# Performance work log

Hardware: AMD Instinct MI355X
Metric: run time of the kernel (lower is better)

Reference implementation:

```python
"""Hybrid bidirectional encoder trunk: DEPTH layers of parallel head-group token mixing
(differential attention | multi-head latent attention | windowed GQA with sinks), a
cross-attention into fixed memory tokens, and a SwiGLU FFN, each sub-layer sandwich-normalised.

Inputs:  x (BATCH, SEQ, D_MODEL) f32, mem (BATCH, MEM_LEN, D_MODEL) f32,
         positions (BATCH, SEQ) int32, per-layer parameters stacked on a leading DEPTH axis.
Output:  (BATCH, SEQ, D_MODEL)
"""
import math
import jax, jax.numpy as jnp
from jax import lax
import numpy as np

D_MODEL = 1024
BATCH = 2
SEQ = 16384
DEPTH = 4

MEM_LEN = 256
HEAD_DIM = 64
DIFF_HEADS = 4
DIFF_QK = 32
DIFF_V = 2 * DIFF_QK
MLA_HEADS = 4
MLA_Q_RANK = 256
MLA_KV_RANK = 128
MLA_NOPE = 64
MLA_ROPE = 32
MLA_V = 64
SWA_Q_HEADS = 8
SWA_KV_HEADS = 2
SWA_GROUP = SWA_Q_HEADS // SWA_KV_HEADS
SWA_WINDOW = 128
D_MIX = DIFF_HEADS * DIFF_V + MLA_HEADS * MLA_V + SWA_Q_HEADS * HEAD_DIM
IN_SIZES = [DIFF_HEADS * 2 * DIFF_QK, DIFF_HEADS * 2 * DIFF_QK, DIFF_HEADS * DIFF_V,
            MLA_Q_RANK, MLA_KV_RANK, MLA_ROPE,
            SWA_Q_HEADS * HEAD_DIM, SWA_KV_HEADS * HEAD_DIM, SWA_KV_HEADS * HEAD_DIM]
D_IN = sum(IN_SIZES)
IN_SPLITS = [int(v) for v in np.cumsum(IN_SIZES)[:-1]]
X_HEADS = 4
X_HEAD_DIM = D_MODEL // X_HEADS
D_FF = -(-8 * D_MODEL // (3 * 256)) * 256

N_ALIBI = DIFF_HEADS + SWA_Q_HEADS
QBLK = 128
ROPE_THETA = 10000.0
EPS = 1e-6


def rmsnorm(x, g):
    xf = x.astype(jnp.float32)
    y = xf * lax.rsqrt(jnp.mean(xf * xf, axis=-1, keepdims=True) + EPS)
    return (y * g.astype(jnp.float32)).astype(x.dtype)


def rope(x, pos):
    half = x.shape[-1] // 2
    inv = ROPE_THETA ** (-jnp.arange(half, dtype=jnp.float32) / half)
    ang = pos.astype(jnp.float32)[..., None] * inv
    ang = ang.reshape(ang.shape[:2] + (1,) * (x.ndim - 3) + (half,))
    cos, sin = jnp.cos(ang), jnp.sin(ang)
    xf = x.astype(jnp.float32)
    x1, x2 = xf[..., :half], xf[..., half:]
    return jnp.concatenate([x1 * cos - x2 * sin, x1 * sin + x2 * cos], axis=-1).astype(x.dtype)


def alibi_slopes():
    return 2.0 ** (-8.0 * jnp.arange(1, N_ALIBI + 1, dtype=jnp.float32) / N_ALIBI)


def diff_attention(q, k, v, pos, slopes, lam):
    B, S, H, _ = q.shape
    nblk = S // QBLK
    scale = 1.0 / math.sqrt(DIFF_QK)
    qb = q.reshape(B, nblk, QBLK, H, 2, DIFF_QK).swapaxes(0, 1)
    pb = pos.reshape(B, nblk, QBLK).swapaxes(0, 1)
    k2 = k.reshape(B, S, H, 2, DIFF_QK)

    def one_block(args):
        qi, pi = args
        s = jnp.einsum('bqhmd,bshmd->bmhqs', qi, k2).astype(jnp.float32) * scale
        dist = jnp.abs(pi[:, :, None] - pos[:, None, :]).astype(jnp.float32)
        s = s - slopes[None, None, :, None, None] * dist[:, None, None]
        p = jax.nn.softmax(s, axis=-1)
        a = p[:, 0] - lam * p[:, 1]
        return jnp.einsum('bhqs,bshd->bqhd', a.astype(v.dtype), v)

    out = lax.map(one_block, (qb, pb))
    return out.swapaxes(0, 1).reshape(B, S, H, DIFF_V)


def mla_attention(q, k, v):
    B, S, H, D = q.shape
    nblk = S // QBLK
    scale = 1.0 / math.sqrt(D)
    qb = q.reshape(B, nblk, QBLK, H, D).swapaxes(0, 1)

    def one_block(qi):
        s = jnp.einsum('bqhd,bshd->bhqs', qi, k).astype(jnp.float32) * scale
        p = jax.nn.softmax(s, axis=-1)
        return jnp.einsum('bhqs,bshd->bqhd', p.astype(v.dtype), v)

    out = lax.map(one_block, qb)
    return out.swapaxes(0, 1).reshape(B, S, H * MLA_V)


def swa_attention(q, k, v, pos, slopes, sinks):
    B, S = q.shape[:2]
    W = SWA_WINDOW
    nblk = S // W
    scale = 1.0 / math.sqrt(HEAD_DIM)

    def band(t):
        pad = [(0, 0), (W, W)] + [(0, 0)] * (t.ndim - 2)
        tp = jnp.pad(t, pad).reshape((t.shape[0], nblk + 2, W) + t.shape[2:])
        return jnp.concatenate([tp[:, :-2], tp[:, 1:-1], tp[:, 2:]], axis=2)

    kb, vb, pkb = band(k), band(v), band(pos)
    valid = band(jnp.ones((1, S), dtype=bool))
    qg = q.reshape(B, nblk, W, SWA_KV_HEADS, SWA_GROUP, HEAD_DIM)
    s = jnp.einsum('bnqkgd,bnskd->bnkgqs', qg, kb).astype(jnp.float32) * scale
    pq = pos.reshape(B, nblk, W)
    dist = jnp.abs(pq[..., :, None] - pkb[..., None, :]).astype(jnp.float32)
    s = s - slopes.reshape(SWA_KV_HEADS, SWA_GROUP)[:, :, None, None] * dist[:, :, None, None]
    offs = jnp.arange(3 * W)[None, :] - W - jnp.arange(W)[:, None]
    mask = (jnp.abs(offs) <= W)[None, None] & valid[:, :, None, :]
    s = jnp.where(mask[:, :, None, None], s, jnp.finfo(jnp.float32).min)
    sink = sinks.astype(jnp.float32).reshape(SWA_KV_HEADS, SWA_GROUP)[:, :, None, None]
    m = jnp.maximum(jnp.max(s, axis=-1, keepdims=True), sink)
    e = jnp.exp(s - m)
    p = e / (jnp.sum(e, axis=-1, keepdims=True) + jnp.exp(sink - m))
    o = jnp.einsum('bnkgqs,bnskd->bnqkgd', p.astype(v.dtype), vb)
    return o.reshape(B, S, SWA_Q_HEADS * HEAD_DIM)


def cross_attention(h, mem_n, w_q, w_kv, w_o):
    B, S, _ = h.shape
    M = mem_n.shape[1]
    q = (h @ w_q).reshape(B, S, X_HEADS, X_HEAD_DIM)
    k, v = jnp.split(mem_n @ w_kv, 2, axis=-1)
    k = k.reshape(B, M, X_HEADS, X_HEAD_DIM)
    v = v.reshape(B, M, X_HEADS, X_HEAD_DIM)
    s = jnp.einsum('bqhd,bmhd->bhqm', q, k).astype(jnp.float32) / math.sqrt(X_HEAD_DIM)
    p = jax.nn.softmax(s, axis=-1)
    o = jnp.einsum('bhqm,bmhd->bqhd', p.astype(v.dtype), v).reshape(B, S, D_MODEL)
    return o @ w_o


def setup_inputs(seed: int = 0) -> dict:
    key = jax.random.key(seed)
    ks = jax.random.split(key, 32)
    f32 = jnp.float32

    def w(k, shape, fan_in):
        return jax.random.normal(k, shape, f32) * fan_in ** -0.5

    def gain(k, shape):
        return 1.0 + 0.02 * jax.random.normal(k, shape, f32)

    offset = jax.random.randint(ks[2], (BATCH, 1), 0, 1024, dtype=jnp.int32)
    positions = offset + jnp.arange(SEQ, dtype=jnp.int32)[None, :]
    return {
        "x": jax.random.normal(ks[0], (BATCH, SEQ, D_MODEL), f32),
        "mem": jax.random.normal(ks[1], (BATCH, MEM_LEN, D_MODEL), f32),
        "positions": positions,
        "g_mix_pre": gain(ks[3], (DEPTH, D_MODEL)),
        "g_mix_post": gain(ks[4], (DEPTH, D_MODEL)),
        "w_in": w(ks[5], (DEPTH, D_MODEL, D_IN), D_MODEL),
        "diff_lambda": 0.1 * jax.random.normal(ks[6], (DEPTH, 4, DIFF_QK), f32),
        "diff_head_g": gain(ks[7], (DEPTH, DIFF_V)),
        "mla_q_norm_g": gain(ks[8], (DEPTH, MLA_Q_RANK)),
        "mla_w_q_up": w(ks[9], (DEPTH, MLA_Q_RANK, MLA_HEADS * (MLA_NOPE + MLA_ROPE)), MLA_Q_RANK),
        "mla_kv_norm_g": gain(ks[10], (DEPTH, MLA_KV_RANK)),
        "mla_w_kv_up": w(ks[11], (DEPTH, MLA_KV_RANK, MLA_HEADS * (MLA_NOPE + MLA_V)), MLA_KV_RANK),
        "swa_sinks": 0.5 * jax.random.normal(ks[12], (DEPTH, SWA_Q_HEADS), f32),
        "w_out": w(ks[13], (DEPTH, D_MIX, D_MODEL), D_MIX),
        "g_x_pre": gain(ks[14], (DEPTH, D_MODEL)),
        "g_x_mem": gain(ks[15], (DEPTH, D_MODEL)),
        "g_x_post": gain(ks[16], (DEPTH, D_MODEL)),
        "w_xq": w(ks[17], (DEPTH, D_MODEL, D_MODEL), D_MODEL),
        "w_xkv": w(ks[18], (DEPTH, D_MODEL, 2 * D_MODEL), D_MODEL),
        "w_xo": w(ks[19], (DEPTH, D_MODEL, D_MODEL), D_MODEL),
        "g_ffn_pre": gain(ks[20], (DEPTH, D_MODEL)),
        "g_ffn_post": gain(ks[21], (DEPTH, D_MODEL)),
        "w_ffn_in": w(ks[22], (DEPTH, D_MODEL, 2 * D_FF), D_MODEL),
        "w_ffn_out": w(ks[23], (DEPTH, D_FF, D_MODEL), D_FF),
    }


def reference(x, mem, positions, g_mix_pre, g_mix_post, w_in, diff_lambda, diff_head_g,
              mla_q_norm_g, mla_w_q_up, mla_kv_norm_g, mla_w_kv_up, swa_sinks, w_out,
              g_x_pre, g_x_mem, g_x_post, w_xq, w_xkv, w_xo,
              g_ffn_pre, g_ffn_post, w_ffn_in, w_ffn_out):
    B, S, _ = x.shape
    slopes = alibi_slopes()
    swa_slopes = slopes[:SWA_Q_HEADS]
    diff_slopes = slopes[SWA_Q_HEADS:]

    for l in range(DEPTH):
        h = rmsnorm(x, g_mix_pre[l])
        (a_q, a_k, a_v, b_cq, b_ckv, b_kr, c_q, c_k, c_v) = jnp.split(h @ w_in[l], IN_SPLITS, axis=-1)

        lam_init = 0.8 - 0.6 * math.exp(-0.3 * l)
        lp = diff_lambda[l].astype(jnp.float32)
        lam = jnp.exp(jnp.sum(lp[0] * lp[1])) - jnp.exp(jnp.sum(lp[2] * lp[3])) + lam_init
        o_a = diff_attention(a_q.reshape(B, S, DIFF_HEADS, 2 * DIFF_QK),
                             a_k.reshape(B, S, DIFF_HEADS, 2 * DIFF_QK),
                             a_v.reshape(B, S, DIFF_HEADS, DIFF_V),
                             positions, diff_slopes, lam)
        o_a = (rmsnorm(o_a, diff_head_g[l]) * (1.0 - lam_init)).reshape(B, S, DIFF_HEADS * DIFF_V)

        qb = (rmsnorm(b_cq, mla_q_norm_g[l]) @ mla_w_q_up[l]).reshape(B, S, MLA_HEADS, MLA_NOPE + MLA_ROPE)
        qb = jnp.concatenate([qb[..., :MLA_NOPE], rope(qb[..., MLA_NOPE:], positions)], axis=-1)
        kvb = (rmsnorm(b_ckv, mla_kv_norm_g[l]) @ mla_w_kv_up[l]).reshape(B, S, MLA_HEADS, MLA_NOPE + MLA_V)
        k_rope = jnp.broadcast_to(rope(b_kr, positions)[:, :, None, :], (B, S, MLA_HEADS, MLA_ROPE))
        kb = jnp.concatenate([kvb[..., :MLA_NOPE], k_rope], axis=-1)
        o_b = mla_attention(qb, kb, kvb[..., MLA_NOPE:])

        o_c = swa_attention(c_q.reshape(B, S, SWA_Q_HEADS, HEAD_DIM),
                            c_k.reshape(B, S, SWA_KV_HEADS, HEAD_DIM),
                            c_v.reshape(B, S, SWA_KV_HEADS, HEAD_DIM),
                            positions, swa_slopes, swa_sinks[l])

        mix = jnp.concatenate([o_a, o_b, o_c], axis=-1) @ w_out[l]
        x = x + rmsnorm(mix, g_mix_post[l])

        xo = cross_attention(rmsnorm(x, g_x_pre[l]), rmsnorm(mem, g_x_mem[l]), w_xq[l], w_xkv[l], w_xo[l])
        x = x + rmsnorm(xo, g_x_post[l])

        gate, up = jnp.split(rmsnorm(x, g_ffn_pre[l]) @ w_ffn_in[l], 2, axis=-1)
        f = (jax.nn.silu(gate) * up) @ w_ffn_out[l]
        x = x + rmsnorm(f, g_ffn_post[l])

    return x
```

## Files before the change

kernel.hip:

```cpp
#include <hip/hip_runtime.h>
#include <hip/hip_cooperative_groups.h>
#include <stdint.h>
#include <stdio.h>
namespace cg = cooperative_groups;

#ifndef SINGLE_LAUNCH
#define SINGLE_LAUNCH 0
#endif

#ifndef ATT_SEL
#define ATT_SEL 7
#endif
#define DI __device__ __forceinline__
typedef unsigned short bf16_t;
typedef __attribute__((ext_vector_type(8))) short bf16x8;
typedef __attribute__((ext_vector_type(16))) float f32x16;
typedef __bf16 bf16x2_t __attribute__((ext_vector_type(2)));
typedef float f32x2_t __attribute__((ext_vector_type(2)));
typedef uint32_t u32x4 __attribute__((ext_vector_type(4)));

constexpr int SEQ = 16384, NTOK = 32768, DM = 1024, DFF = 2816, DIN = 1952, DEPTH = 4;
constexpr float LOG2E = 1.4426950408889634f;
constexpr float EPSN = 1e-6f;
constexpr int NTHREADS = 256;
constexpr int SMEM_BYTES = 73728;

constexpr size_t MiB = 1ull << 20;
constexpr size_t OFF_W = 0, OFF_H = 33 * MiB, OFF_Y = 97 * MiB, OFF_BIG = 225 * MiB, OFF_SM = 417 * MiB;
constexpr size_t WO_IN = 0;
constexpr size_t WO_QUP = WO_IN + 2048 * 1024;
constexpr size_t WO_KVUP = WO_QUP + 384 * 256;
constexpr size_t WO_OUT = WO_KVUP + 512 * 128;
constexpr size_t WO_XQ = WO_OUT + 1024 * 1024;
constexpr size_t WO_XKV = WO_XQ + 1024 * 1024;
constexpr size_t WO_XO = WO_XKV + 2048 * 1024;
constexpr size_t WO_FI = WO_XO + 1024 * 1024;
constexpr size_t WO_FO = WO_FI + 5632 * 1024;

struct Params {
  const float* x_in; const float* mem; const int* pos;
  const float* g_mix_pre; const float* g_mix_post; const float* w_in; const float* diff_lambda; const float* diff_head_g;
  const float* mla_q_norm_g; const float* mla_w_q_up; const float* mla_kv_norm_g; const float* mla_w_kv_up;
  const float* swa_sinks; const float* w_out; const float* g_x_pre; const float* g_x_mem; const float* g_x_post;
  const float* w_xq; const float* w_xkv; const float* w_xo; const float* g_ffn_pre; const float* g_ffn_post;
  const float* w_ffn_in; const float* w_ffn_out;
  float* xres;
  char* ws;
  int phase_begin, phase_end, pad0, pad1;
};

DI uint32_t pack2(float a, float b) { f32x2_t v = {a, b}; bf16x2_t r = __builtin_convertvector(v, bf16x2_t); return __builtin_bit_cast(uint32_t, r); }
DI bf16_t tobf(float a) { return (bf16_t)(pack2(a, 0.f) & 0xffffu); }
DI float frombf(uint32_t v) { return __uint_as_float(v << 16); }
DI f32x16 mfma32(bf16x8 a, bf16x8 b, f32x16 c) { return __builtin_amdgcn_mfma_f32_32x32x16_bf16(a, b, c, 0, 0, 0); }
DI int opaque_tid() { int t = threadIdx.x; asm volatile("" : "+v"(t)); return t; }
DI float fexp2(float x) { return __builtin_amdgcn_exp2f(x); }
DI float wave_sum(float v) {
#pragma unroll
  for (int o = 32; o >= 1; o >>= 1) v += __shfl_xor(v, o);
  return v;
}
DI float rope_inv(int i) { return exp2f(-(float)i * 0.8304820237218406f); }
DI void sincos_red(float ang, float& s, float& c) {
  double a = (double)ang;
  double k = rint(a * 0.15915494309189535);
  float r = (float)(a - k * 6.283185307179586);
  s = sinf(r); c = cosf(r);
}
DI void store_vt(bf16_t* rowbase, int tok32, int g, int h, float v0, float v1, float v2, float v3) {
  int pos = tok32 + 16 * (g >> 1) + 8 * h + 4 * (g & 1);
  uint2 u; u.x = pack2(v0, v1); u.y = pack2(v2, v3);
  *(uint2*)(rowbase + pos) = u;
}

DI void convert_weights(const Params& p, int l, char* smem) {
  const int tid = opaque_tid();
  bf16_t* W = (bf16_t*)(p.ws + OFF_W);
  float* tile = (float*)smem;
  for (int t = blockIdx.x; t < 7840; t += gridDim.x) {
    const float* src; int K, N, lt, mode = 0; bf16_t* dst;
    if (t < 976)       { src = p.w_in + (size_t)l * 1024 * 1952;      K = 1024; N = 1952; dst = W + WO_IN;   lt = t; }
    else if (t < 1024) { src = p.mla_w_q_up + (size_t)l * 256 * 384;  K = 256;  N = 384;  dst = W + WO_QUP;  lt = t - 976; }
    else if (t < 1056) { src = p.mla_w_kv_up + (size_t)l * 128 * 512; K = 128;  N = 512;  dst = W + WO_KVUP; lt = t - 1024; }
    else if (t < 1568) { src = p.w_out + (size_t)l * 1024 * 1024;     K = 1024; N = 1024; dst = W + WO_OUT;  lt = t - 1056; }
    else if (t < 2080) { src = p.w_xq + (size_t)l * 1024 * 1024;      K = 1024; N = 1024; dst = W + WO_XQ;   lt = t - 1568; }
    else if (t < 3104) { src = p.w_xkv + (size_t)l * 1024 * 2048;     K = 1024; N = 2048; dst = W + WO_XKV;  lt = t - 2080; }
    else if (t < 3616) { src = p.w_xo + (size_t)l * 1024 * 1024;      K = 1024; N = 1024; dst = W + WO_XO;   lt = t - 3104; }
    else if (t < 6432) { src = p.w_ffn_in + (size_t)l * 1024 * 5632;  K = 1024; N = 5632; dst = W + WO_FI;   lt = t - 3616; mode = 1; }
    else               { src = p.w_ffn_out + (size_t)l * 2816 * 1024; K = 2816; N = 1024; dst = W + WO_FO;   lt = t - 6432; }
    const int nNt = N >> 5;
    const int k0 = (lt / nNt) * 64, n0 = (lt % nNt) * 32;
#pragma unroll
    for (int it = 0; it < 8; ++it) {
      int i = it * 8 + (tid >> 5), j = tid & 31;
      tile[i * 33 + j] = src[(size_t)(k0 + i) * N + n0 + j];
    }
    __syncthreads();
#pragma unroll
    for (int it = 0; it < 4; ++it) {
      int jn = it * 8 + (tid >> 5), kp = tid & 31;
      float a = tile[(2 * kp) * 33 + jn], b = tile[(2 * kp + 1) * 33 + jn];
      int n = n0 + jn, drow = n;
      if (mode == 1) drow = (n < DFF) ? ((n >> 5) * 64 + (n & 31)) : ((((n - DFF) >> 5) * 64) + 32 + ((n - DFF) & 31));
      *(uint32_t*)(dst + (size_t)drow * K + k0 + 2 * kp) = pack2(a, b);
    }
    __syncthreads();
  }
  uint32_t* padp = (uint32_t*)(W + WO_IN + (size_t)1952 * 1024);
  for (int i = blockIdx.x * NTHREADS + tid; i < 49152; i += gridDim.x * NTHREADS) padp[i] = 0u;
}

template <bool RES, bool NORM2>
DI void row_op(const float* xsrc, const float* Yrow, const float* gpost, float* xdst, const float* gnext, bf16_t* Hout, int lane) {
  float4 xv[4];
#pragma unroll
  for (int j = 0; j < 4; ++j) xv[j] = *(const float4*)(xsrc + j * 256 + lane * 4);
  if (RES) {
    float4 yv[4]; float ss = 0.f;
#pragma unroll
    for (int j = 0; j < 4; ++j) { yv[j] = *(const float4*)(Yrow + j * 256 + lane * 4); ss += yv[j].x * yv[j].x + yv[j].y * yv[j].y + yv[j].z * yv[j].z + yv[j].w * yv[j].w; }
    ss = wave_sum(ss);
    float rs = rsqrtf(ss * (1.f / 1024.f) + EPSN);
#pragma unroll
    for (int j = 0; j < 4; ++j) {
      float4 g = *(const float4*)(gpost + j * 256 + lane * 4);
      xv[j].x += yv[j].x * rs * g.x; xv[j].y += yv[j].y * rs * g.y; xv[j].z += yv[j].z * rs * g.z; xv[j].w += yv[j].w * rs * g.w;
      *(float4*)(xdst + j * 256 + lane * 4) = xv[j];
    }
  }
  if (NORM2) {
    float ss = 0.f;
#pragma unroll
    for (int j = 0; j < 4; ++j) ss += xv[j].x * xv[j].x + xv[j].y * xv[j].y + xv[j].z * xv[j].z + xv[j].w * xv[j].w;
    ss = wave_sum(ss);
    float rs = rsqrtf(ss * (1.f / 1024.f) + EPSN);
#pragma unroll
    for (int j = 0; j < 4; ++j) {
      float4 g = *(const float4*)(gnext + j * 256 + lane * 4);
      uint2 u; u.x = pack2(xv[j].x * rs * g.x, xv[j].y * rs * g.y); u.y = pack2(xv[j].z * rs * g.z, xv[j].w * rs * g.w);
      *(uint2*)(Hout + j * 256 + lane * 4) = u;
    }
  }
}

enum { EPI_F32 = 0, EPI_PROJ, EPI_XKV, EPI_QUP, EPI_KVUP, EPI_XQ, EPI_SWIGLU };

template <int EPI>
DI void gemm_epilogue(const Params& p, const f32x16 (&acc)[2][2], int m0, int n0, int wm, int wn, int l31, int h) {
  bf16_t* PROJ = (bf16_t*)(p.ws + OFF_BIG);
#pragma unroll
  for (int i = 0; i < 2; ++i) {
    const int rb = m0 + wm * 64 + i * 32;
#pragma unroll
    for (int jn = 0; jn < 2; ++jn) {
      const int cb = n0 + wn * 64 + jn * 32;
      const int col = cb + l31;
      if (EPI == EPI_F32) {
        float* Y = (float*)(p.ws + OFF_Y);
#pragma unroll
        for (int r = 0; r < 16; ++r) { int row = rb + 8 * (r >> 2) + 4 * h + (r & 3); Y[(size_t)row * 1024 + col] = acc[i][jn][r]; }
      } else if (EPI == EPI_XQ) {
        const float sc = LOG2E * 0.0625f;
#pragma unroll
        for (int r = 0; r < 16; ++r) { int row = rb + 8 * (r >> 2) + 4 * h + (r & 3); PROJ[(size_t)row * 1024 + col] = tobf(acc[i][jn][r] * sc); }
      } else if (EPI == EPI_PROJ) {
        if (cb >= DIN) continue;
        if (cb >= 512 && cb < 768) {
          bf16_t* VtA = (bf16_t*)(p.ws + OFF_Y + 72 * MiB);
          int c2 = col - 512; int b = rb / SEQ, tok32 = rb % SEQ;
          bf16_t* rowp = VtA + ((size_t)(b * 4 + (c2 >> 6)) * 64 + (c2 & 63)) * SEQ;
#pragma unroll
          for (int g = 0; g < 4; ++g) store_vt(rowp, tok32, g, h, acc[i][jn][4 * g], acc[i][jn][4 * g + 1], acc[i][jn][4 * g + 2], acc[i][jn][4 * g + 3]);
        } else if (cb >= 1824) {
          bf16_t* VtC = (bf16_t*)(p.ws + OFF_Y + 104 * MiB);
          int c2 = col - 1824; int b = rb / SEQ, tok32 = rb % SEQ;
          bf16_t* rowp = VtC + ((size_t)(b * 2 + (c2 >> 6)) * 64 + (c2 & 63)) * SEQ;
#pragma unroll
          for (int g = 0; g < 4; ++g) store_vt(rowp, tok32, g, h, acc[i][jn][4 * g], acc[i][jn][4 * g + 1], acc[i][jn][4 * g + 2], acc[i][jn][4 * g + 3]);
        } else {
          float sc = 1.f;
          if (cb < 256) sc = LOG2E * 0.17677669529663687f;
          else if (cb >= 1184 && cb < 1696) sc = LOG2E * 0.125f;
#pragma unroll
          for (int r = 0; r < 16; ++r) { int row = rb + 8 * (r >> 2) + 4 * h + (r & 3); PROJ[(size_t)row * 2048 + col] = tobf(acc[i][jn][r] * sc); }
        }
      } else if (EPI == EPI_XKV) {
        if (cb < 1024) {
          bf16_t* KX = (bf16_t*)(p.ws + OFF_SM + 1 * MiB);
#pragma unroll
          for (int r = 0; r < 16; ++r) { int row = rb + 8 * (r >> 2) + 4 * h + (r & 3); KX[(size_t)row * 1024 + col] = tobf(acc[i][jn][r]); }
        } else {
          bf16_t* VtX = (bf16_t*)(p.ws + OFF_SM + 2 * MiB);
          int c2 = col - 1024; int b = rb >> 8, tok32 = rb & 255;
          bf16_t* rowp = VtX + ((size_t)(b * 4 + (c2 >> 8)) * 256 + (c2 & 255)) * 256;
#pragma unroll
          for (int g = 0; g < 4; ++g) store_vt(rowp, tok32, g, h, acc[i][jn][4 * g], acc[i][jn][4 * g + 1], acc[i][jn][4 * g + 2], acc[i][jn][4 * g + 3]);
        }
      } else if (EPI == EPI_QUP) {
        bf16_t* QB = (bf16_t*)(p.ws + OFF_Y + 24 * MiB);
        const float sc = LOG2E * 0.10206207261596575f;
        const bool ropeblk = (cb % 96) == 64;
        const float inv = rope_inv(l31 & 15);
#pragma unroll
        for (int r = 0; r < 16; ++r) {
          int row = rb + 8 * (r >> 2) + 4 * h + (r & 3);
          float v = acc[i][jn][r] * sc;
          if (ropeblk) {
            float other = __shfl_xor(v, 16);
            float ang = (float)p.pos[row] * inv;
            float s, c; sincos_red(ang, s, c);
            v = (l31 < 16) ? (v * c - other * s) : (other * s + v * c);
          }
          QB[(size_t)row * 384 + col] = tobf(v);
        }
      } else if (EPI == EPI_KVUP) {
        int head = cb >> 7, within = cb & 127;
        if (within < 64) {
          bf16_t* KB = (bf16_t*)(p.ws + OFF_Y + 48 * MiB);
#pragma unroll
          for (int r = 0; r < 16; ++r) { int row = rb + 8 * (r >> 2) + 4 * h + (r & 3); KB[(size_t)row * 384 + head * 96 + within + l31] = tobf(acc[i][jn][r]); }
        } else {
          bf16_t* VtB = (bf16_t*)(p.ws + OFF_Y + 88 * MiB);
          int dv = within - 64 + l31; int b = rb / SEQ, tok32 = rb % SEQ;
          bf16_t* rowp = VtB + ((size_t)(b * 4 + head) * 64 + dv) * SEQ;
#pragma unroll
          for (int g = 0; g < 4; ++g) store_vt(rowp, tok32, g, h, acc[i][jn][4 * g], acc[i][jn][4 * g + 1], acc[i][jn][4 * g + 2], acc[i][jn][4 * g + 3]);
        }
      } else if (EPI == EPI_SWIGLU) {
        if (jn == 0) {
          bf16_t* F = (bf16_t*)(p.ws + OFF_BIG);
          const int oc = ((n0 + wn * 64) >> 1) + l31;
#pragma unroll
          for (int r = 0; r < 16; ++r) {
            int row = rb + 8 * (r >> 2) + 4 * h + (r & 3);
            float g = acc[i][0][r], u = acc[i][1][r];
            float sg = g / (1.f + fexp2(-g * LOG2E));
            F[(size_t)row * DFF + oc] = tobf(sg * u);
          }
        }
      }
    }
  }
}

template <int EPI>
DI void gemm_phase(const Params& p, char* smem, const bf16_t* A, int lda, const bf16_t* Wt, int K, int nM, int nN, int xcdmap) {
  const int tid = opaque_tid(), lane = tid & 63, w = tid >> 6, l31 = lane & 31, h = lane >> 5;
  const int wm = w >> 1, wn = w & 1;
  bf16_t* sm = (bf16_t*)smem;
  constexpr int LDSROW = 72;
  constexpr int BUFE = 256 * LDSROW;
  const int nk = K >> 6;
  int total, start, step;
  const int xcd = blockIdx.x & 7;
  if (xcdmap) { total = (nM >> 3) * nN; start = blockIdx.x >> 3; step = gridDim.x >> 3; }
  else { total = nM * nN; start = blockIdx.x; step = gridDim.x; }
  for (int j = start; j < total; j += step) {
    int mt, nt;
    if (xcdmap) { int g = j / (8 * nN), r = j % (8 * nN); nt = r >> 3; mt = xcd * (nM >> 3) + g * 8 + (r & 7); }
    else { mt = j / nN; nt = j % nN; }
    const int m0 = mt * 128, n0 = nt * 128;
    const bf16_t* Ag = A + (size_t)m0 * lda;
    const bf16_t* Bg = Wt + (size_t)n0 * K;
    f32x16 acc[2][2];
#pragma unroll
    for (int i = 0; i < 2; ++i)
#pragma unroll
      for (int jn = 0; jn < 2; ++jn)
#pragma unroll
        for (int r = 0; r < 16; ++r) acc[i][jn][r] = 0.f;
    u32x4 ra[4], rb[4];
#pragma unroll
    for (int i = 0; i < 4; ++i) {
      int c = tid + 256 * i, row = c >> 3, ch = c & 7;
      ra[i] = *(const u32x4*)(Ag + (size_t)row * lda + ch * 8);
      rb[i] = *(const u32x4*)(Bg + (size_t)row * K + ch * 8);
    }
#pragma unroll
    for (int i = 0; i < 4; ++i) {
      int c = tid + 256 * i, row = c >> 3, ch = c & 7;
      *(u32x4*)(sm + row * LDSROW + ch * 8) = ra[i];
      *(u32x4*)(sm + (128 + row) * LDSROW + ch * 8) = rb[i];
    }
    __syncthreads();
    for (int kt = 0; kt < nk; ++kt) {
      const bool more = (kt + 1 < nk);
      if (more) {
#pragma unroll
        for (int i = 0; i < 4; ++i) {
          int c = tid + 256 * i, row = c >> 3, ch = c & 7;
          ra[i] = *(const u32x4*)(Ag + (size_t)row * lda + (kt + 1) * 64 + ch * 8);
          rb[i] = *(const u32x4*)(Bg + (size_t)row * K + (kt + 1) * 64 + ch * 8);
        }
      }
      const bf16_t* As = sm + (kt & 1) * BUFE;
      const bf16_t* Bs = As + 128 * LDSROW;
#pragma unroll
      for (int ks = 0; ks < 4; ++ks) {
        bf16x8 a0 = *(const bf16x8*)(As + (wm * 64 + l31) * LDSROW + ks * 16 + 8 * h);
        bf16x8 a1 = *(const bf16x8*)(As + (wm * 64 + 32 + l31) * LDSROW + ks * 16 + 8 * h);
        bf16x8 b0 = *(const bf16x8*)(Bs + (wn * 64 + l31) * LDSROW + ks * 16 + 8 * h);
        bf16x8 b1 = *(const bf16x8*)(Bs + (wn * 64 + 32 + l31) * LDSROW + ks * 16 + 8 * h);
        acc[0][0] = mfma32(a0, b0, acc[0][0]);
        acc[0][1] = mfma32(a0, b1, acc[0][1]);
        acc[1][0] = mfma32(a1, b0, acc[1][0]);
        acc[1][1] = mfma32(a1, b1, acc[1][1]);
      }
      if (more) {
        bf16_t* dsm = sm + ((kt + 1) & 1) * BUFE;
#pragma unroll
        for (int i = 0; i < 4; ++i) {
          int c = tid + 256 * i, row = c >> 3, ch = c & 7;
          *(u32x4*)(dsm + row * LDSROW + ch * 8) = ra[i];
          *(u32x4*)(dsm + (128 + row) * LDSROW + ch * 8) = rb[i];
        }
      }
      __syncthreads();
    }
    gemm_epilogue<EPI>(p, acc, m0, n0, wm, wn, l31, h);
  }
}

template <int DQK, int NMAP, int DV, int KIND, bool PREFETCH>
DI void attn_unit(char* smem, const bf16_t* Qp, int ldq, const bf16_t* Kp, int ldk, const bf16_t* Vt, int ldv,
                                       int kt0, int kt1, const int* posq, const int* posk, float slope2, float sink2, int q0idx,
                                       float lam, const float* headg, float outscale, bf16_t* Op, int ldo) {
  constexpr int KROW = NMAP * DQK + 8, VROW = 72;
  constexpr int KBYTES = 64 * KROW * 2, VBYTES = DV * VROW * 2, BUFBYTES = KBYTES + VBYTES + 256;
  constexpr int CH = NMAP * DQK / 8, KCH = CH / 4, VCH = DV / 32;
  constexpr int NKS = DQK / 16, NDB = DV / 32;
  const int tid = opaque_tid(), lane = tid & 63, w = tid >> 6, l31 = lane & 31, h = lane >> 5;

  bf16x8 qf[NMAP][NKS];
  {
    const bf16_t* qrow = Qp + (size_t)(32 * w + l31) * ldq;
#pragma unroll
    for (int m = 0; m < NMAP; ++m)
#pragma unroll
      for (int ks = 0; ks < NKS; ++ks) qf[m][ks] = *(const bf16x8*)(qrow + m * DQK + ks * 16 + 8 * h);
  }
  float pq = 0.f;
  if (KIND == 0 || KIND == 2) pq = (float)posq[32 * w + l31];
  const int qidx = q0idx + 32 * w + l31;

  f32x16 O[NMAP][NDB];
  float mrun[NMAP], lrun[NMAP];
#pragma unroll
  for (int m = 0; m < NMAP; ++m) {
#pragma unroll
    for (int db = 0; db < NDB; ++db)
#pragma unroll
      for (int r = 0; r < 16; ++r) O[m][db][r] = 0.f;
    if (KIND == 2) { mrun[m] = sink2; lrun[m] = (h == 0) ? 1.f : 0.f; }
    else { mrun[m] = -1e30f; lrun[m] = 0.f; }
  }

  u32x4 kreg[KCH], vreg[VCH]; float pkreg = 0.f;
#define LOAD_REGS(kt_) do { \
    _Pragma("unroll") for (int i_ = 0; i_ < KCH; ++i_) { int c_ = tid + 256 * i_, row_ = c_ / CH, ch_ = c_ % CH; kreg[i_] = *(const u32x4*)(Kp + (size_t)((kt_) * 64 + row_) * ldk + ch_ * 8); } \
    _Pragma("unroll") for (int i_ = 0; i_ < VCH; ++i_) { int c_ = tid + 256 * i_, row_ = c_ >> 3, ch_ = c_ & 7; vreg[i_] = *(const u32x4*)(Vt + (size_t)row_ * ldv + (kt_) * 64 + ch_ * 8); } \
    if (KIND == 0 || KIND == 2) { pkreg = (float)posk[(kt_) * 64 + (tid & 63)]; } } while (0)
#define COPY_TILE(kt_) do { \
    bf16_t* Ks_ = (bf16_t*)smem; bf16_t* Vs_ = (bf16_t*)(smem + KBYTES); \
    _Pragma("unroll") for (int i0_ = 0; i0_ < KCH; i0_ += 4) { \
      u32x4 t_[4]; \
      _Pragma("unroll") for (int i_ = 0; i_ < 4; ++i_) if (i0_ + i_ < KCH) { int c_ = tid + 256 * (i0_ + i_), row_ = c_ / CH, ch_ = c_ % CH; t_[i_] = *(const u32x4*)(Kp + (size_t)((kt_) * 64 + row_) * ldk + ch_ * 8); } \
      _Pragma("unroll") for (int i_ = 0; i_ < 4; ++i_) if (i0_ + i_ < KCH) { int c_ = tid + 256 * (i0_ + i_), row_ = c_ / CH, ch_ = c_ % CH; *(u32x4*)(Ks_ + row_ * KROW + ch_ * 8) = t_[i_]; } \
      __builtin_amdgcn_sched_barrier(0); } \
    _Pragma("unroll") for (int i_ = 0; i_ < VCH; ++i_) { int c_ = tid + 256 * i_, row_ = c_ >> 3, ch_ = c_ & 7; u32x4 t_ = *(const u32x4*)(Vt + (size_t)row_ * ldv + (kt_) * 64 + ch_ * 8); *(u32x4*)(Vs_ + row_ * VROW + ch_ * 8) = t_; } \
    } while (0)
#define STORE_REGS(buf_) do { \
    char* base_ = smem + (buf_) * BUFBYTES; \
    bf16_t* Ks_ = (bf16_t*)base_; bf16_t* Vs_ = (bf16_t*)(base_ + KBYTES); float* Ps_ = (float*)(base_ + KBYTES + VBYTES); \
    _Pragma("unroll") for (int i_ = 0; i_ < KCH; ++i_) { int c_ = tid + 256 * i_, row_ = c_ / CH, ch_ = c_ % CH; *(u32x4*)(Ks_ + row_ * KROW + ch_ * 8) = kreg[i_]; } \
    _Pragma("unroll") for (int i_ = 0; i_ < VCH; ++i_) { int c_ = tid + 256 * i_, row_ = c_ >> 3, ch_ = c_ & 7; *(u32x4*)(Vs_ + row_ * VROW + ch_ * 8) = vreg[i_]; } \
    if (KIND == 0 || KIND == 2) { if (tid < 64) Ps_[tid] = pkreg; } } while (0)

  __syncthreads();
  if (PREFETCH) { LOAD_REGS(kt0); STORE_REGS(0); } else { COPY_TILE(kt0); }
  __syncthreads();

#pragma unroll 1
  for (int kt = kt0; kt < kt1; ++kt) {
    const int cur = PREFETCH ? ((kt - kt0) & 1) : 0;
    const bool more = (kt + 1 < kt1);
    if (PREFETCH && more) LOAD_REGS(kt + 1);
    {
      const char* base = smem + cur * BUFBYTES;
      const bf16_t* Ks = (const bf16_t*)base; const bf16_t* Vs = (const bf16_t*)(base + KBYTES); const float* Ps = (const float*)(base + KBYTES + VBYTES);
#pragma unroll
      for (int m = 0; m < NMAP; ++m) {
        f32x16 S[2];
#pragma unroll
        for (int mb = 0; mb < 2; ++mb)
#pragma unroll
          for (int r = 0; r < 16; ++r) S[mb][r] = 0.f;
#pragma unroll
        for (int ks = 0; ks < NKS; ++ks) {
          bf16x8 a0 = *(const bf16x8*)(Ks + (l31) * KROW + m * DQK + ks * 16 + 8 * h);
          bf16x8 a1 = *(const bf16x8*)(Ks + (32 + l31) * KROW + m * DQK + ks * 16 + 8 * h);
          S[0] = mfma32(a0, qf[m][ks], S[0]);
          S[1] = mfma32(a1, qf[m][ks], S[1]);
          if ((ks & 1) == 1) __builtin_amdgcn_sched_barrier(0);
        }
        if (KIND == 0 || KIND == 2) {
#pragma unroll
          for (int mb = 0; mb < 2; ++mb)
#pragma unroll
            for (int g = 0; g < 4; ++g) {
              float4 pk4 = *(const float4*)(Ps + mb * 32 + 8 * g + 4 * h);
#pragma unroll
              for (int i = 0; i < 4; ++i) {
                const float pkv = (i == 0) ? pk4.x : (i == 1) ? pk4.y : (i == 2) ? pk4.z : pk4.w;
                float s = S[mb][4 * g + i] - slope2 * fabsf(pq - pkv);
                if (KIND == 2) {
                  int kidx = kt * 64 + mb * 32 + 8 * g + 4 * h + i;
                  int dd = kidx - qidx; dd = dd < 0 ? -dd : dd;
                  if (dd > 128) s = -1e30f;
                }
                S[mb][4 * g + i] = s;
              }
            }
        }
        __builtin_amdgcn_sched_barrier(0);
        float mx = S[0][0];
#pragma unroll
        for (int mb = 0; mb < 2; ++mb)
#pragma unroll
          for (int r = 0; r < 16; ++r) mx = fmaxf(mx, S[mb][r]);
        mx = fmaxf(mx, __shfl_xor(mx, 32));
        const float mnew = fmaxf(mrun[m], mx);
        const float alpha = fexp2(mrun[m] - mnew);
        mrun[m] = mnew;
        float rs = 0.f;
#pragma unroll
        for (int mb = 0; mb < 2; ++mb)
#pragma unroll
          for (int r = 0; r < 16; ++r) { float pv = fexp2(S[mb][r] - mnew); S[mb][r] = pv; rs += pv; }
        lrun[m] = lrun[m] * alpha + rs;
#pragma unroll
        for (int db = 0; db < NDB; ++db)
#pragma unroll
          for (int r = 0; r < 16; ++r) O[m][db][r] *= alpha;
        bf16x8 pf[4];
#pragma unroll
        for (int mb = 0; mb < 2; ++mb)
#pragma unroll
          for (int s = 0; s < 2; ++s) {
            u32x4 u;
            u[0] = pack2(S[mb][8 * s + 0], S[mb][8 * s + 1]); u[1] = pack2(S[mb][8 * s + 2], S[mb][8 * s + 3]);
            u[2] = pack2(S[mb][8 * s + 4], S[mb][8 * s + 5]); u[3] = pack2(S[mb][8 * s + 6], S[mb][8 * s + 7]);
            pf[mb * 2 + s] = __builtin_bit_cast(bf16x8, u);
          }
#pragma unroll
        for (int db = 0; db < NDB; ++db) {
#pragma unroll
          for (int kk = 0; kk < 4; ++kk) {
            bf16x8 a = *(const bf16x8*)(Vs + (db * 32 + l31) * VROW + kk * 16 + 8 * h);
            O[m][db] = mfma32(a, pf[kk], O[m][db]);
          }
          __builtin_amdgcn_sched_barrier(0);
        }
      }
    }
    if (PREFETCH) {
      if (more) STORE_REGS(cur ^ 1);
      __syncthreads();
    } else {
      __syncthreads();
      if (more) { COPY_TILE(kt + 1); __syncthreads(); }
    }
  }

  float inv[NMAP];
#pragma unroll
  for (int m = 0; m < NMAP; ++m) { float lt = lrun[m] + __shfl_xor(lrun[m], 32); inv[m] = 1.f / lt; }
  bf16_t* orow = Op + (size_t)(32 * w + l31) * ldo;
  if (KIND == 0) {
    float ss = 0.f;
#pragma unroll
    for (int db = 0; db < NDB; ++db)
#pragma unroll
      for (int r = 0; r < 16; ++r) {
        float o = O[0][db][r] * inv[0] - lam * (O[NMAP - 1][db][r] * inv[NMAP - 1]);
        O[0][db][r] = o; ss += o * o;
      }
    ss += __shfl_xor(ss, 32);
    const float rs = rsqrtf(ss * (1.f / 64.f) + EPSN) * outscale;
#pragma unroll
    for (int db = 0; db < NDB; ++db)
#pragma unroll
      for (int g = 0; g < 4; ++g) {
        int dv = db * 32 + 8 * g + 4 * h;
        float4 gg = *(const float4*)(headg + dv);
        uint2 u; u.x = pack2(O[0][db][4 * g] * rs * gg.x, O[0][db][4 * g + 1] * rs * gg.y);
        u.y = pack2(O[0][db][4 * g + 2] * rs * gg.z, O[0][db][4 * g + 3] * rs * gg.w);
        *(uint2*)(orow + dv) = u;
      }
  } else {
#pragma unroll
    for (int db = 0; db < NDB; ++db)
#pragma unroll
      for (int g = 0; g < 4; ++g) {
        int dv = db * 32 + 8 * g + 4 * h;
        uint2 u; u.x = pack2(O[0][db][4 * g] * inv[0], O[0][db][4 * g + 1] * inv[0]);
        u.y = pack2(O[0][db][4 * g + 2] * inv[0], O[0][db][4 * g + 3] * inv[0]);
        *(uint2*)(orow + dv) = u;
      }
  }
}

#undef LOAD_REGS
#undef COPY_TILE
#undef STORE_REGS
DI void phase_rows_init_or_res3(const Params& p, int l, bool init, char* smem) {
  const int tid_ = opaque_tid(); const int lane = tid_ & 63, w = tid_ >> 6;
  bf16_t* H = (bf16_t*)(p.ws + OFF_H);
  const float* Y = (const float*)(p.ws + OFF_Y);
  const int nl = init ? 0 : l + 1;
  for (int row = blockIdx.x * 4 + w; row < NTOK; row += gridDim.x * 4) {
    size_t ro = (size_t)row * 1024;
    if (init) row_op<false, true>(p.x_in + ro, nullptr, nullptr, nullptr, p.g_mix_pre, H + ro, lane);
    else if (l < DEPTH - 1) row_op<true, true>(p.xres + ro, Y + ro, p.g_ffn_post + l * 1024, p.xres + ro, p.g_mix_pre + (l + 1) * 1024, H + ro, lane);
    else row_op<true, false>(p.xres + ro, Y + ro, p.g_ffn_post + l * 1024, p.xres + ro, nullptr, nullptr, lane);
  }
  if (nl < DEPTH) {
    bf16_t* MEMN = (bf16_t*)(p.ws + OFF_SM);
    for (int row = blockIdx.x * 4 + w; row < 512; row += gridDim.x * 4) {
      size_t ro = (size_t)row * 1024;
      row_op<false, true>(p.mem + ro, nullptr, nullptr, nullptr, p.g_x_mem + nl * 1024, MEMN + ro, lane);
    }
    convert_weights(p, nl, smem);
  }
}

DI void phase_rows_res(const Params& p, const float* xsrc, const float* gpost, const float* gnext) {
  const int tid_ = opaque_tid(); const int lane = tid_ & 63, w = tid_ >> 6;
  bf16_t* H = (bf16_t*)(p.ws + OFF_H);
  const float* Y = (const float*)(p.ws + OFF_Y);
  for (int row = blockIdx.x * 4 + w; row < NTOK; row += gridDim.x * 4) {
    size_t ro = (size_t)row * 1024;
    row_op<true, true>(xsrc + ro, Y + ro, gpost, p.xres + ro, gnext, H + ro, lane);
  }
}

DI void phase_rows_mla(const Params& p, int l) {
  const int tid_ = opaque_tid(); const int lane = tid_ & 63, w = tid_ >> 6;
  const bf16_t* PROJ = (const bf16_t*)(p.ws + OFF_BIG);
  bf16_t* MLAN = (bf16_t*)(p.ws + OFF_Y);
  bf16_t* KB = (bf16_t*)(p.ws + OFF_Y + 48 * MiB);
  const float* gq = p.mla_q_norm_g + l * 256;
  const float* gkv = p.mla_kv_norm_g + l * 128;
  for (int row = blockIdx.x * 4 + w; row < NTOK; row += gridDim.x * 4) {
    const bf16_t* pr = PROJ + (size_t)row * 2048;
    uint2 cq = *(const uint2*)(pr + 768 + lane * 4);
    uint32_t ckv = *(const uint32_t*)(pr + 1024 + lane * 2);
    float q0 = frombf(cq.x & 0xffffu), q1 = frombf(cq.x >> 16), q2 = frombf(cq.y & 0xffffu), q3 = frombf(cq.y >> 16);
    float k0 = frombf(ckv & 0xffffu), k1 = frombf(ckv >> 16);
    float ssq = wave_sum(q0 * q0 + q1 * q1 + q2 * q2 + q3 * q3);
    float ssk = wave_sum(k0 * k0 + k1 * k1);
    float rq = rsqrtf(ssq * (1.f / 256.f) + EPSN), rk = rsqrtf(ssk * (1.f / 128.f) + EPSN);
    float4 g4 = *(const float4*)(gq + lane * 4);
    float2 g2 = *(const float2*)(gkv + lane * 2);
    uint2 u; u.x = pack2(q0 * rq * g4.x, q1 * rq * g4.y); u.y = pack2(q2 * rq * g4.z, q3 * rq * g4.w);
    *(uint2*)(MLAN + (size_t)row * 384 + lane * 4) = u;
    *(uint32_t*)(MLAN + (size_t)row * 384 + 256 + lane * 2) = pack2(k0 * rk * g2.x, k1 * rk * g2.y);
    if (lane < 16) {
      float x1 = frombf(pr[1152 + lane]), x2 = frombf(pr[1152 + 16 + lane]);
      float ang = (float)p.pos[row] * rope_inv(lane);
      float s, c; sincos_red(ang, s, c);
      bf16_t o1 = tobf(x1 * c - x2 * s), o2 = tobf(x1 * s + x2 * c);
      bf16_t* kb = KB + (size_t)row * 384;
#pragma unroll
      for (int hd = 0; hd < 4; ++hd) { kb[hd * 96 + 64 + lane] = o1; kb[hd * 96 + 80 + lane] = o2; }
    }
  }
}

DI void phase_attn(const Params& p, int l, char* smem) {
  const int xcd = blockIdx.x & 7, slot = blockIdx.x >> 3, nslots = gridDim.x >> 3;
  const bf16_t* PROJ = (const bf16_t*)(p.ws + OFF_BIG);
  bf16_t* MIX = (bf16_t*)(p.ws + OFF_BIG + 128 * MiB);
  const bf16_t* QB = (const bf16_t*)(p.ws + OFF_Y + 24 * MiB);
  const bf16_t* KB = (const bf16_t*)(p.ws + OFF_Y + 48 * MiB);
  const bf16_t* VtA = (const bf16_t*)(p.ws + OFF_Y + 72 * MiB);
  const bf16_t* VtB = (const bf16_t*)(p.ws + OFF_Y + 88 * MiB);
  const bf16_t* VtC = (const bf16_t*)(p.ws + OFF_Y + 104 * MiB);
  const float* lp = p.diff_lambda + l * 128;
  float d0 = 0.f, d1 = 0.f;
  for (int i = 0; i < 32; ++i) { d0 += lp[i] * lp[32 + i]; d1 += lp[64 + i] * lp[96 + i]; }
  const float lam_init = 0.8f - 0.6f * expf(-0.3f * (float)l);
  const float lam = expf(d0) - expf(d1) + lam_init;
  const int b = xcd >> 2, head = xcd & 3;
  if (ATT_SEL & 1) {
    const float slope2 = exp2f(-8.f * (float)(9 + head) / 12.f) * LOG2E;
    for (int qb = slot; qb < 128; qb += nslots) {
      const size_t t0 = (size_t)b * SEQ + qb * 128;
      attn_unit<32, 2, 64, 0, true>(smem, PROJ + t0 * 2048 + head * 64, 2048, PROJ + (size_t)b * SEQ * 2048 + 256 + head * 64, 2048,
                                    VtA + (size_t)(b * 4 + head) * 64 * SEQ, SEQ, 0, SEQ / 64, p.pos + t0, p.pos + (size_t)b * SEQ, slope2, 0.f, qb * 128,
                                    lam, p.diff_head_g + l * 64, 1.f - lam_init, MIX + t0 * 1024 + head * 64, 1024);
    }
  }
  if (ATT_SEL & 2) for (int qb = slot; qb < 128; qb += nslots) {
    const size_t t0 = (size_t)b * SEQ + qb * 128;
    attn_unit<96, 1, 64, 1, true>(smem, QB + t0 * 384 + head * 96, 384, KB + (size_t)b * SEQ * 384 + head * 96, 384,
                                  VtB + (size_t)(b * 4 + head) * 64 * SEQ, SEQ, 0, SEQ / 64, nullptr, nullptr, 0.f, 0.f, qb * 128,
                                  0.f, nullptr, 1.f, MIX + t0 * 1024 + 256 + head * 64, 1024);
  }
  if (ATT_SEL & 4) for (int j = slot; j < 256; j += nslots) {
    const int hq = (xcd & 3) * 2 + (j >> 7), qb = j & 127, kvh = hq >> 2;
    const size_t t0 = (size_t)b * SEQ + qb * 128;
    const float slope2 = exp2f(-8.f * (float)(hq + 1) / 12.f) * LOG2E;
    const float sink2 = p.swa_sinks[l * 8 + hq] * LOG2E;
    int kt0 = 2 * qb - 2, kt1 = 2 * qb + 4;
    if (kt0 < 0) kt0 = 0;
    if (kt1 > SEQ / 64) kt1 = SEQ / 64;
    attn_unit<64, 1, 64, 2, true>(smem, PROJ + t0 * 2048 + 1184 + hq * 64, 2048, PROJ + (size_t)b * SEQ * 2048 + 1696 + kvh * 64, 2048,
                                  VtC + (size_t)(b * 2 + kvh) * 64 * SEQ, SEQ, kt0, kt1, p.pos + t0, p.pos + (size_t)b * SEQ, slope2, sink2, qb * 128,
                                  0.f, nullptr, 1.f, MIX + t0 * 1024 + 512 + hq * 64, 1024);
  }
}

DI void phase_xattn(const Params& p, char* smem) {
  const int xcd = blockIdx.x & 7, slot = blockIdx.x >> 3, nslots = gridDim.x >> 3;
  const bf16_t* QX = (const bf16_t*)(p.ws + OFF_BIG);
  bf16_t* OX = (bf16_t*)(p.ws + OFF_BIG + 64 * MiB);
  const bf16_t* KX = (const bf16_t*)(p.ws + OFF_SM + 1 * MiB);
  const bf16_t* VtX = (const bf16_t*)(p.ws + OFF_SM + 2 * MiB);
  const int b = xcd >> 2, head = xcd & 3;
  for (int j = slot; j < 512; j += nslots) {
    const int dvh = j >> 7, qb = j & 127;
    const size_t t0 = (size_t)b * SEQ + qb * 128;
    attn_unit<256, 1, 64, 3, false>(smem, QX + t0 * 1024 + head * 256, 1024, KX + (size_t)b * 256 * 1024 + head * 256, 1024,
                                     VtX + ((size_t)(b * 4 + head) * 256 + dvh * 64) * 256, 256, 0, 4, nullptr, nullptr, 0.f, 0.f, 0,
                                     0.f, nullptr, 1.f, OX + t0 * 1024 + head * 256 + dvh * 64, 1024);
  }
}

DI void run_phase(const Params& p, int ph, char* smem) {
  bf16_t* W = (bf16_t*)(p.ws + OFF_W);
  bf16_t* H = (bf16_t*)(p.ws + OFF_H);
  bf16_t* BIG = (bf16_t*)(p.ws + OFF_BIG);
  if (ph == 0) { phase_rows_init_or_res3(p, 0, true, smem); return; }
  const int l = (ph - 1) / 13, s = (ph - 1) % 13;
  switch (s) {
    case 0:
      gemm_phase<EPI_PROJ>(p, smem, H, 1024, W + WO_IN, 1024, 256, 16, 1);
      gemm_phase<EPI_XKV>(p, smem, (const bf16_t*)(p.ws + OFF_SM), 1024, W + WO_XKV, 1024, 4, 16, 0);
      break;
    case 1: phase_rows_mla(p, l); break;
    case 2:
      gemm_phase<EPI_QUP>(p, smem, (const bf16_t*)(p.ws + OFF_Y), 384, W + WO_QUP, 256, 256, 3, 1);
      gemm_phase<EPI_KVUP>(p, smem, (const bf16_t*)(p.ws + OFF_Y) + 256, 384, W + WO_KVUP, 128, 256, 4, 1);
      break;
    case 3: phase_attn(p, l, smem); break;
    case 4: gemm_phase<EPI_F32>(p, smem, BIG + (size_t)64 * MiB, 1024, W + WO_OUT, 1024, 256, 8, 1); break;
    case 5: phase_rows_res(p, l == 0 ? p.x_in : p.xres, p.g_mix_post + l * 1024, p.g_x_pre + l * 1024); break;
    case 6: gemm_phase<EPI_XQ>(p, smem, H, 1024, W + WO_XQ, 1024, 256, 8, 1); break;
    case 7: phase_xattn(p, smem); break;
    case 8: gemm_phase<EPI_F32>(p, smem, BIG + (size_t)32 * MiB, 1024, W + WO_XO, 1024, 256, 8, 1); break;
    case 9: phase_rows_res(p, p.xres, p.g_x_post + l * 1024, p.g_ffn_pre + l * 1024); break;
    case 10: gemm_phase<EPI_SWIGLU>(p, smem, H, 1024, W + WO_FI, 1024, 256, 44, 1); break;
    case 11: gemm_phase<EPI_F32>(p, smem, BIG, DFF, W + WO_FO, DFF, 256, 8, 1); break;
    case 12: phase_rows_init_or_res3(p, l, false, smem); break;
  }
}

constexpr int NPHASES = 1 + 13 * DEPTH;

__global__ void __launch_bounds__(NTHREADS, 2) fwd_megakernel(Params p) {
  __shared__ __attribute__((aligned(16))) char smem[SMEM_BYTES];
  cg::grid_group grid = cg::this_grid();
  for (int ph = p.phase_begin; ph < p.phase_end; ++ph) {
    run_phase(p, ph, smem);
    if (ph + 1 < p.phase_end) grid.sync();
  }
}

extern "C" void kernel_launch(void* const* d_in, const int* in_sizes, int n_in, void* d_out, int out_size, void* d_ws, size_t ws_size,
                              hipStream_t stream) {
  static int grid_blocks = 0;
  if (!grid_blocks) {
    int dev = 0, cus = 0, per_cu = 0;
    hipGetDevice(&dev);
    hipDeviceGetAttribute(&cus, hipDeviceAttributeMultiprocessorCount, dev);
    hipOccupancyMaxActiveBlocksPerMultiprocessor(&per_cu, fwd_megakernel, NTHREADS, 0);
    if (per_cu > 2) per_cu = 2;
    if (per_cu < 1) per_cu = 1;
    grid_blocks = cus * per_cu;
    grid_blocks &= ~7;
  }
  Params p{};
  p.x_in = (const float*)d_in[0]; p.mem = (const float*)d_in[1]; p.pos = (const int*)d_in[2];
  p.g_mix_pre = (const float*)d_in[3]; p.g_mix_post = (const float*)d_in[4]; p.w_in = (const float*)d_in[5];
  p.diff_lambda = (const float*)d_in[6]; p.diff_head_g = (const float*)d_in[7]; p.mla_q_norm_g = (const float*)d_in[8];
  p.mla_w_q_up = (const float*)d_in[9]; p.mla_kv_norm_g = (const float*)d_in[10]; p.mla_w_kv_up = (const float*)d_in[11];
  p.swa_sinks = (const float*)d_in[12]; p.w_out = (const float*)d_in[13]; p.g_x_pre = (const float*)d_in[14];
  p.g_x_mem = (const float*)d_in[15]; p.g_x_post = (const float*)d_in[16]; p.w_xq = (const float*)d_in[17];
  p.w_xkv = (const float*)d_in[18]; p.w_xo = (const float*)d_in[19]; p.g_ffn_pre = (const float*)d_in[20];
  p.g_ffn_post = (const float*)d_in[21]; p.w_ffn_in = (const float*)d_in[22]; p.w_ffn_out = (const float*)d_in[23];
  p.xres = (float*)d_out; p.ws = (char*)d_ws;
#if SINGLE_LAUNCH
  p.phase_begin = 0; p.phase_end = NPHASES;
  void* args[] = {&p};
  hipError_t e = hipLaunchCooperativeKernel((void*)fwd_megakernel, dim3(grid_blocks), dim3(NTHREADS), args, 0, stream);
  if (e != hipSuccess) fprintf(stderr, "cooperative launch failed: %s (grid %d)\n", hipGetErrorString(e), grid_blocks);
#else
  for (int ph = 0; ph < NPHASES; ++ph) {
    p.phase_begin = ph; p.phase_end = ph + 1;
    fwd_megakernel<<<dim3(grid_blocks), dim3(NTHREADS), 0, stream>>>(p);
  }
#endif
}
```

Measured before the change: 19.39 ms.

## Switch to single cooperative launch with XCD-hierarchical barrier and retuned GEMMs

Makes the default a single cooperative megakernel launch and replaces most grid.sync calls with a custom two-level barrier: per-XCD counters, then a top-level counter, with spin timeouts. It also adds a wider-N GEMM variant with XCD-aware tile assignment and double-buffered K prefetch, stores f32 GEMM outputs as bf16, and uses nontemporal loads and stores in the row ops. Weight conversion is vectorised, and attention units gain a retry path that reruns failed units. These changes aim to cut launch and barrier overhead and memory traffic, at the cost of bf16 rounding of intermediate outputs and reliance on spin barriers and co-residency.

After: 15.73 ms. 1.23x faster.

```diff
diff --git a/kernel.hip b/kernel.hip
--- a/kernel.hip
+++ b/kernel.hip
@@ -5,9 +5,12 @@
 namespace cg = cooperative_groups;
 
 #ifndef SINGLE_LAUNCH
-#define SINGLE_LAUNCH 0
+#define SINGLE_LAUNCH 1
 #endif
 
+#ifndef PROBE_DUP
+#define PROBE_DUP 0
+#endif
 #ifndef ATT_SEL
 #define ATT_SEL 7
 #endif
@@ -18,6 +21,8 @@
 typedef __bf16 bf16x2_t __attribute__((ext_vector_type(2)));
 typedef float f32x2_t __attribute__((ext_vector_type(2)));
 typedef uint32_t u32x4 __attribute__((ext_vector_type(4)));
+typedef uint32_t u32x2 __attribute__((ext_vector_type(2)));
+typedef float f32x4 __attribute__((ext_vector_type(4)));
 
 constexpr int SEQ = 16384, NTOK = 32768, DM = 1024, DFF = 2816, DIN = 1952, DEPTH = 4;
 constexpr float LOG2E = 1.4426950408889634f;
@@ -26,7 +31,7 @@
 constexpr int SMEM_BYTES = 73728;
 
 constexpr size_t MiB = 1ull << 20;
-constexpr size_t OFF_W = 0, OFF_H = 33 * MiB, OFF_Y = 97 * MiB, OFF_BIG = 225 * MiB, OFF_SM = 417 * MiB;
+constexpr size_t OFF_W = 0, OFF_H = 33 * MiB, OFF_Y = 97 * MiB, OFF_BIG = 225 * MiB, OFF_SM = 417 * MiB, OFF_BAR = 421 * MiB;
 constexpr size_t WO_IN = 0;
 constexpr size_t WO_QUP = WO_IN + 2048 * 1024;
 constexpr size_t WO_KVUP = WO_QUP + 384 * 256;
@@ -60,6 +65,10 @@
   for (int o = 32; o >= 1; o >>= 1) v += __shfl_xor(v, o);
   return v;
 }
+DI float half_max(float v) {
+  auto r = __builtin_amdgcn_permlane32_swap(__float_as_uint(v), __float_as_uint(v), false, false);
+  return fmaxf(__uint_as_float(r[0]), __uint_as_float(r[1]));
+}
 DI float rope_inv(int i) { return exp2f(-(float)i * 0.8304820237218406f); }
 DI void sincos_red(float ang, float& s, float& c) {
   double a = (double)ang;
@@ -71,6 +80,69 @@
   int pos = tok32 + 16 * (g >> 1) + 8 * h + 4 * (g & 1);
   uint2 u; u.x = pack2(v0, v1); u.y = pack2(v2, v3);
   *(uint2*)(rowbase + pos) = u;
+}
+
+
+#define XB_TMO      128
+#define XB_XCNT(j)  (256  + 64 * (j))
+#define XB_XSUB(j)  (1280 + 64 * (j))
+#define XB_XGEN(j)  (2304 + 64 * (j))
+#define XB_TOP      3328
+#define XB_TOPGEN   3392
+#define XCD_BAR_WORDS 3456
+#define XB_SPIN_CAP (1u << 22)
+#define LAS __attribute__((address_space(3)))
+DI unsigned xb_ld(unsigned* p)              { return __hip_atomic_load(p, __ATOMIC_RELAXED, __HIP_MEMORY_SCOPE_AGENT); }
+DI unsigned xb_add(unsigned* p, unsigned v) { return __hip_atomic_fetch_add(p, v, __ATOMIC_RELAXED, __HIP_MEMORY_SCOPE_AGENT); }
+DI unsigned xb_xcc_id() { return (unsigned)__builtin_amdgcn_s_getreg((3 << 11) | 20) & 0xFu; }
+#define XB_SPIN(cond, bar) do { unsigned _sp = 0; while (cond) { __builtin_amdgcn_s_sleep(1); \
+    if ((++_sp & 255u) == 0u) { if (xb_ld(&(bar)[XB_TMO])) break; if (_sp > XB_SPIN_CAP) { atomicAdd(&(bar)[XB_TMO], 1u); break; } } } } while (0)
+struct XcdBarrier { unsigned* bar; unsigned x; volatile LAS unsigned* st; };
+DI XcdBarrier xcd_barrier_post(unsigned* bar, volatile LAS unsigned* st) {
+  XcdBarrier b; b.bar = bar; b.x = xb_xcc_id(); b.st = st;
+  if (threadIdx.x == 0) (void)xb_add(&bar[XB_XCNT(b.x)], 1u);
+  return b;
+}
+DI void xcd_barrier_complete(unsigned* bar, unsigned x, unsigned& nloc, unsigned& nx) {
+  const unsigned G = gridDim.x * gridDim.y * gridDim.z;
+  unsigned sum, cnt, mine, sp = 0u;
+  for (;;) {
+    sum = 0u; cnt = 0u; mine = 0u;
+#pragma unroll
+    for (unsigned j = 0; j < 16; ++j) { const unsigned c = xb_ld(&bar[XB_XCNT(j)]); sum += c; cnt += (c > 0u) ? 1u : 0u; mine = (j == x) ? c : mine; }
+    if (sum == G) break;
+    __builtin_amdgcn_s_sleep(1);
+    if ((++sp & 255u) == 0u) { if (xb_ld(&bar[XB_TMO])) break; if (sp > XB_SPIN_CAP) { atomicAdd(&bar[XB_TMO], 1u); break; } }
+  }
+  nloc = mine > 0u ? mine : 1u; nx = cnt > 0u ? cnt : 1u;
+}
+DI void xcd_barrier(const XcdBarrier& b) {
+  asm volatile("s_waitcnt vmcnt(0)" ::: "memory");
+  __syncthreads();
+  if (threadIdx.x == 0) {
+    unsigned* bar = b.bar;
+    __builtin_amdgcn_s_waitcnt(0);
+    unsigned nloc = b.st[0], nx = b.st[1];
+    if (nloc == 0u) { xcd_barrier_complete(bar, b.x, nloc, nx); b.st[0] = nloc; b.st[1] = nx; }
+    const unsigned old = xb_add(&bar[XB_XSUB(b.x)], 1u);
+    const unsigned gen = old / nloc;
+    if (old + 1u == (gen + 1u) * nloc) {
+      __builtin_amdgcn_fence(__ATOMIC_RELEASE, "agent");
+      asm volatile("s_waitcnt vmcnt(0)" ::: "memory");
+      const unsigned og = xb_add(&bar[XB_TOP], 1u);
+      const unsigned tg = og / nx;
+      if (og + 1u == (tg + 1u) * nx) xb_add(&bar[XB_TOPGEN], 1u);
+      else XB_SPIN(xb_ld(&bar[XB_TOPGEN]) == tg, bar);
+      __builtin_amdgcn_fence(__ATOMIC_ACQUIRE, "agent");
+      xb_add(&bar[XB_XGEN(b.x)], 1u);
+      asm volatile("s_waitcnt vmcnt(0)" ::: "memory");
+    } else {
+      XB_SPIN(xb_ld(&bar[XB_XGEN(b.x)]) == gen, bar);
+      __builtin_amdgcn_fence(__ATOMIC_ACQUIRE, "agent");
+      asm volatile("s_waitcnt vmcnt(0)" ::: "memory");
+    }
+  }
+  __syncthreads();
 }
 
 DI void convert_weights(const Params& p, int l, char* smem) {
@@ -91,18 +163,22 @@
     const int nNt = N >> 5;
     const int k0 = (lt / nNt) * 64, n0 = (lt % nNt) * 32;
 #pragma unroll
-    for (int it = 0; it < 8; ++it) {
-      int i = it * 8 + (tid >> 5), j = tid & 31;
-      tile[i * 33 + j] = src[(size_t)(k0 + i) * N + n0 + j];
+    for (int it = 0; it < 2; ++it) {
+      const int c = tid + 256 * it, i = c >> 3, j4 = (c & 7) * 4;
+      const float4 v = *(const float4*)(src + (size_t)(k0 + i) * N + n0 + j4);
+      tile[i * 33 + j4] = v.x; tile[i * 33 + j4 + 1] = v.y; tile[i * 33 + j4 + 2] = v.z; tile[i * 33 + j4 + 3] = v.w;
     }
     __syncthreads();
-#pragma unroll
-    for (int it = 0; it < 4; ++it) {
-      int jn = it * 8 + (tid >> 5), kp = tid & 31;
-      float a = tile[(2 * kp) * 33 + jn], b = tile[(2 * kp + 1) * 33 + jn];
+    {
+      const int jn = tid & 31, kg = (tid >> 5) * 8;
+      u32x4 o;
+      o[0] = pack2(tile[(kg + 0) * 33 + jn], tile[(kg + 1) * 33 + jn]);
+      o[1] = pack2(tile[(kg + 2) * 33 + jn], tile[(kg + 3) * 33 + jn]);
+      o[2] = pack2(tile[(kg + 4) * 33 + jn], tile[(kg + 5) * 33 + jn]);
+      o[3] = pack2(tile[(kg + 6) * 33 + jn], tile[(kg + 7) * 33 + jn]);
       int n = n0 + jn, drow = n;
       if (mode == 1) drow = (n < DFF) ? ((n >> 5) * 64 + (n & 31)) : ((((n - DFF) >> 5) * 64) + 32 + ((n - DFF) & 31));
-      *(uint32_t*)(dst + (size_t)drow * K + k0 + 2 * kp) = pack2(a, b);
+      *(u32x4*)(dst + (size_t)drow * K + k0 + kg) = o;
     }
     __syncthreads();
   }
@@ -111,21 +187,25 @@
 }
 
 template <bool RES, bool NORM2>
-DI void row_op(const float* xsrc, const float* Yrow, const float* gpost, float* xdst, const float* gnext, bf16_t* Hout, int lane) {
+DI void row_op(const float* xsrc, const bf16_t* Yrow, const float* gpost, float* xdst, const float* gnext, bf16_t* Hout, int lane) {
   float4 xv[4];
 #pragma unroll
-  for (int j = 0; j < 4; ++j) xv[j] = *(const float4*)(xsrc + j * 256 + lane * 4);
+  for (int j = 0; j < 4; ++j) { const f32x4 t_ = __builtin_nontemporal_load((const f32x4*)(xsrc + j * 256 + lane * 4)); xv[j].x = t_[0]; xv[j].y = t_[1]; xv[j].z = t_[2]; xv[j].w = t_[3]; }
   if (RES) {
     float4 yv[4]; float ss = 0.f;
 #pragma unroll
-    for (int j = 0; j < 4; ++j) { yv[j] = *(const float4*)(Yrow + j * 256 + lane * 4); ss += yv[j].x * yv[j].x + yv[j].y * yv[j].y + yv[j].z * yv[j].z + yv[j].w * yv[j].w; }
+    for (int j = 0; j < 4; ++j) {
+      const u32x2 yt_ = __builtin_nontemporal_load((const u32x2*)(Yrow + j * 256 + lane * 4)); uint2 yu; yu.x = yt_[0]; yu.y = yt_[1];
+      yv[j].x = frombf(yu.x & 0xffffu); yv[j].y = frombf(yu.x >> 16); yv[j].z = frombf(yu.y & 0xffffu); yv[j].w = frombf(yu.y >> 16);
+      ss += yv[j].x * yv[j].x + yv[j].y * yv[j].y + yv[j].z * yv[j].z + yv[j].w * yv[j].w;
+    }
     ss = wave_sum(ss);
     float rs = rsqrtf(ss * (1.f / 1024.f) + EPSN);
 #pragma unroll
     for (int j = 0; j < 4; ++j) {
       float4 g = *(const float4*)(gpost + j * 256 + lane * 4);
       xv[j].x += yv[j].x * rs * g.x; xv[j].y += yv[j].y * rs * g.y; xv[j].z += yv[j].z * rs * g.z; xv[j].w += yv[j].w * rs * g.w;
-      *(float4*)(xdst + j * 256 + lane * 4) = xv[j];
+      { f32x4 t_; t_[0] = xv[j].x; t_[1] = xv[j].y; t_[2] = xv[j].z; t_[3] = xv[j].w; __builtin_nontemporal_store(t_, (f32x4*)(xdst + j * 256 + lane * 4)); }
     }
   }
   if (NORM2) {
@@ -145,20 +225,20 @@
 
 enum { EPI_F32 = 0, EPI_PROJ, EPI_XKV, EPI_QUP, EPI_KVUP, EPI_XQ, EPI_SWIGLU };
 
-template <int EPI>
-DI void gemm_epilogue(const Params& p, const f32x16 (&acc)[2][2], int m0, int n0, int wm, int wn, int l31, int h) {
+template <int EPI, int NB>
+DI void gemm_epilogue(const Params& p, const f32x16 (&acc)[2][NB], int m0, int n0, int wm, int wn, int l31, int h) {
   bf16_t* PROJ = (bf16_t*)(p.ws + OFF_BIG);
 #pragma unroll
   for (int i = 0; i < 2; ++i) {
     const int rb = m0 + wm * 64 + i * 32;
 #pragma unroll
-    for (int jn = 0; jn < 2; ++jn) {
-      const int cb = n0 + wn * 64 + jn * 32;
+    for (int jn = 0; jn < NB; ++jn) {
+      const int cb = n0 + wn * (32 * NB) + jn * 32;
       const int col = cb + l31;
       if (EPI == EPI_F32) {
-        float* Y = (float*)(p.ws + OFF_Y);
-#pragma unroll
-        for (int r = 0; r < 16; ++r) { int row = rb + 8 * (r >> 2) + 4 * h + (r & 3); Y[(size_t)row * 1024 + col] = acc[i][jn][r]; }
+        bf16_t* Y = (bf16_t*)(p.ws + OFF_Y);
+#pragma unroll
+        for (int r = 0; r < 16; ++r) { int row = rb + 8 * (r >> 2) + 4 * h + (r & 3); Y[(size_t)row * 1024 + col] = tobf(acc[i][jn][r]); }
       } else if (EPI == EPI_XQ) {
         const float sc = LOG2E * 0.0625f;
 #pragma unroll
@@ -227,13 +307,13 @@
           for (int g = 0; g < 4; ++g) store_vt(rowp, tok32, g, h, acc[i][jn][4 * g], acc[i][jn][4 * g + 1], acc[i][jn][4 * g + 2], acc[i][jn][4 * g + 3]);
         }
       } else if (EPI == EPI_SWIGLU) {
-        if (jn == 0) {
+        if ((jn & 1) == 0) {
           bf16_t* F = (bf16_t*)(p.ws + OFF_BIG);
-          const int oc = ((n0 + wn * 64) >> 1) + l31;
+          const int oc = (cb >> 1) + l31;
 #pragma unroll
           for (int r = 0; r < 16; ++r) {
             int row = rb + 8 * (r >> 2) + 4 * h + (r & 3);
-            float g = acc[i][0][r], u = acc[i][1][r];
+            float g = acc[i][jn][r], u = acc[i][jn + 1 < NB ? jn + 1 : jn][r];
             float sg = g / (1.f + fexp2(-g * LOG2E));
             F[(size_t)row * DFF + oc] = tobf(sg * u);
           }
@@ -269,97 +349,200 @@
       for (int jn = 0; jn < 2; ++jn)
 #pragma unroll
         for (int r = 0; r < 16; ++r) acc[i][jn][r] = 0.f;
-    u32x4 ra[4], rb[4];
-#pragma unroll
-    for (int i = 0; i < 4; ++i) {
-      int c = tid + 256 * i, row = c >> 3, ch = c & 7;
-      ra[i] = *(const u32x4*)(Ag + (size_t)row * lda + ch * 8);
-      rb[i] = *(const u32x4*)(Bg + (size_t)row * K + ch * 8);
-    }
-#pragma unroll
-    for (int i = 0; i < 4; ++i) {
-      int c = tid + 256 * i, row = c >> 3, ch = c & 7;
-      *(u32x4*)(sm + row * LDSROW + ch * 8) = ra[i];
-      *(u32x4*)(sm + (128 + row) * LDSROW + ch * 8) = rb[i];
-    }
+    u32x4 ra0[4], rb0[4], ra1[4], rb1[4];
+#define G_LOAD(RA, RB, kt_) do { _Pragma("unroll") for (int i_ = 0; i_ < 4; ++i_) { int c_ = tid + 256 * i_, row_ = c_ >> 3, ch_ = c_ & 7; \
+      RA[i_] = *(const u32x4*)(Ag + (size_t)row_ * lda + (kt_) * 64 + ch_ * 8); RB[i_] = *(const u32x4*)(Bg + (size_t)row_ * K + (kt_) * 64 + ch_ * 8); } } while (0)
+#define G_STORE(RA, RB, buf_) do { bf16_t* d_ = sm + (buf_) * BUFE; _Pragma("unroll") for (int i_ = 0; i_ < 4; ++i_) { int c_ = tid + 256 * i_, row_ = c_ >> 3, ch_ = c_ & 7; \
+      *(u32x4*)(d_ + row_ * LDSROW + ch_ * 8) = RA[i_]; *(u32x4*)(d_ + (128 + row_) * LDSROW + ch_ * 8) = RB[i_]; } } while (0)
+#define G_COMPUTE(buf_) do { const bf16_t* As_ = sm + (buf_) * BUFE; const bf16_t* Bs_ = As_ + 128 * LDSROW; \
+      _Pragma("unroll") for (int ks_ = 0; ks_ < 4; ++ks_) { \
+        bf16x8 a0_ = *(const bf16x8*)(As_ + (wm * 64 + l31) * LDSROW + ks_ * 16 + 8 * h); \
+        bf16x8 a1_ = *(const bf16x8*)(As_ + (wm * 64 + 32 + l31) * LDSROW + ks_ * 16 + 8 * h); \
+        bf16x8 b0_ = *(const bf16x8*)(Bs_ + (wn * 64 + l31) * LDSROW + ks_ * 16 + 8 * h); \
+        bf16x8 b1_ = *(const bf16x8*)(Bs_ + (wn * 64 + 32 + l31) * LDSROW + ks_ * 16 + 8 * h); \
+        acc[0][0] = mfma32(a0_, b0_, acc[0][0]); acc[0][1] = mfma32(a0_, b1_, acc[0][1]); \
+        acc[1][0] = mfma32(a1_, b0_, acc[1][0]); acc[1][1] = mfma32(a1_, b1_, acc[1][1]); } } while (0)
+    G_LOAD(ra0, rb0, 0);
+    G_STORE(ra0, rb0, 0);
+    G_LOAD(ra0, rb0, 1);
+    if (nk > 2) G_LOAD(ra1, rb1, 2);
+    __syncthreads();
+    for (int kt = 0; kt < nk; kt += 2) {
+      G_COMPUTE(0);
+      G_STORE(ra0, rb0, 1);
+      if (kt + 3 < nk) G_LOAD(ra0, rb0, kt + 3);
+      __syncthreads();
+      G_COMPUTE(1);
+      if (kt + 2 < nk) G_STORE(ra1, rb1, 0);
+      if (kt + 4 < nk) G_LOAD(ra1, rb1, kt + 4);
+      __syncthreads();
+    }
+#undef G_LOAD
+#undef G_STORE
+#undef G_COMPUTE
+    gemm_epilogue<EPI, 2>(p, acc, m0, n0, wm, wn, l31, h);
+  }
+}
+
+template <int EPI>
+DI void gemm_phase_w(const Params& p, char* smem, const bf16_t* A, int lda, const bf16_t* Wt, int K, int nM, int nN) {
+  const int tid = opaque_tid(), lane = tid & 63, w = tid >> 6, l31 = lane & 31, h = lane >> 5;
+  const int wm = w >> 1, wn = w & 1;
+  bf16_t* sm = (bf16_t*)smem;
+  constexpr int LR = 40;
+  constexpr int BUFE = 384 * LR;
+  const int nk = K >> 5;
+  const int xcd = blockIdx.x & 7;
+  const int total = (nM >> 3) * nN, start = blockIdx.x >> 3, step = gridDim.x >> 3;
+  for (int j = start; j < total; j += step) {
+    const int g = j / (8 * nN), r8 = j % (8 * nN);
+    const int nt = r8 >> 3, mt = xcd * (nM >> 3) + g * 8 + (r8 & 7);
+    const int m0 = mt * 128, n0 = nt * 256;
+    const bf16_t* Ag = A + (size_t)m0 * lda;
+    const bf16_t* Bg = Wt + (size_t)n0 * K;
+    f32x16 acc[2][4];
+#pragma unroll
+    for (int i = 0; i < 2; ++i)
+#pragma unroll
+      for (int jn = 0; jn < 4; ++jn)
+#pragma unroll
+        for (int r = 0; r < 16; ++r) acc[i][jn][r] = 0.f;
+    u32x4 ra[2], rb[4];
+#define W_LOAD(kt_) do { \
+      _Pragma("unroll") for (int i_ = 0; i_ < 2; ++i_) { int c_ = tid + 256 * i_, row_ = c_ >> 2, ch_ = c_ & 3; ra[i_] = *(const u32x4*)(Ag + (size_t)row_ * lda + (kt_) * 32 + ch_ * 8); } \
+      _Pragma("unroll") for (int i_ = 0; i_ < 4; ++i_) { int c_ = tid + 256 * i_, row_ = c_ >> 2, ch_ = c_ & 3; rb[i_] = *(const u32x4*)(Bg + (size_t)row_ * K + (kt_) * 32 + ch_ * 8); } } while (0)
+#define W_STORE(buf_) do { bf16_t* d_ = sm + (buf_) * BUFE; \
+      _Pragma("unroll") for (int i_ = 0; i_ < 2; ++i_) { int c_ = tid + 256 * i_, row_ = c_ >> 2, ch_ = c_ & 3; *(u32x4*)(d_ + row_ * LR + ch_ * 8) = ra[i_]; } \
+      _Pragma("unroll") for (int i_ = 0; i_ < 4; ++i_) { int c_ = tid + 256 * i_, row_ = c_ >> 2, ch_ = c_ & 3; *(u32x4*)(d_ + (128 + row_) * LR + ch_ * 8) = rb[i_]; } } while (0)
+    W_LOAD(0); W_STORE(0);
     __syncthreads();
     for (int kt = 0; kt < nk; ++kt) {
       const bool more = (kt + 1 < nk);
-      if (more) {
-#pragma unroll
-        for (int i = 0; i < 4; ++i) {
-          int c = tid + 256 * i, row = c >> 3, ch = c & 7;
-          ra[i] = *(const u32x4*)(Ag + (size_t)row * lda + (kt + 1) * 64 + ch * 8);
-          rb[i] = *(const u32x4*)(Bg + (size_t)row * K + (kt + 1) * 64 + ch * 8);
+      if (more) W_LOAD(kt + 1);
+      const bf16_t* As = sm + (kt & 1) * BUFE;
+      const bf16_t* Bs = As + 128 * LR;
+#pragma unroll
+      for (int ks = 0; ks < 2; ++ks) {
+        bf16x8 a0 = *(const bf16x8*)(As + (wm * 64 + l31) * LR + ks * 16 + 8 * h);
+        bf16x8 a1 = *(const bf16x8*)(As + (wm * 64 + 32 + l31) * LR + ks * 16 + 8 * h);
+#pragma unroll
+        for (int jn = 0; jn < 4; ++jn) {
+          bf16x8 b = *(const bf16x8*)(Bs + (wn * 128 + jn * 32 + l31) * LR + ks * 16 + 8 * h);
+          acc[0][jn] = mfma32(a0, b, acc[0][jn]);
+          acc[1][jn] = mfma32(a1, b, acc[1][jn]);
         }
       }
-      const bf16_t* As = sm + (kt & 1) * BUFE;
-      const bf16_t* Bs = As + 128 * LDSROW;
-#pragma unroll
-      for (int ks = 0; ks < 4; ++ks) {
-        bf16x8 a0 = *(const bf16x8*)(As + (wm * 64 + l31) * LDSROW + ks * 16 + 8 * h);
-        bf16x8 a1 = *(const bf16x8*)(As + (wm * 64 + 32 + l31) * LDSROW + ks * 16 + 8 * h);
-        bf16x8 b0 = *(const bf16x8*)(Bs + (wn * 64 + l31) * LDSROW + ks * 16 + 8 * h);
-        bf16x8 b1 = *(const bf16x8*)(Bs + (wn * 64 + 32 + l31) * LDSROW + ks * 16 + 8 * h);
-        acc[0][0] = mfma32(a0, b0, acc[0][0]);
-        acc[0][1] = mfma32(a0, b1, acc[0][1]);
-        acc[1][0] = mfma32(a1, b0, acc[1][0]);
-        acc[1][1] = mfma32(a1, b1, acc[1][1]);
-      }
-      if (more) {
-        bf16_t* dsm = sm + ((kt + 1) & 1) * BUFE;
-#pragma unroll
-        for (int i = 0; i < 4; ++i) {
-          int c = tid + 256 * i, row = c >> 3, ch = c & 7;
-          *(u32x4*)(dsm + row * LDSROW + ch * 8) = ra[i];
-          *(u32x4*)(dsm + (128 + row) * LDSROW + ch * 8) = rb[i];
-        }
-      }
+      if (more) W_STORE((kt + 1) & 1);
       __syncthreads();
     }
-    gemm_epilogue<EPI>(p, acc, m0, n0, wm, wn, l31, h);
-  }
-}
-
-template <int DQK, int NMAP, int DV, int KIND, bool PREFETCH>
-DI void attn_unit(char* smem, const bf16_t* Qp, int ldq, const bf16_t* Kp, int ldk, const bf16_t* Vt, int ldv,
-                                       int kt0, int kt1, const int* posq, const int* posk, float slope2, float sink2, int q0idx,
-                                       float lam, const float* headg, float outscale, bf16_t* Op, int ldo) {
-  constexpr int KROW = NMAP * DQK + 8, VROW = 72;
-  constexpr int KBYTES = 64 * KROW * 2, VBYTES = DV * VROW * 2, BUFBYTES = KBYTES + VBYTES + 256;
-  constexpr int CH = NMAP * DQK / 8, KCH = CH / 4, VCH = DV / 32;
+#undef W_LOAD
+#undef W_STORE
+    gemm_epilogue<EPI, 4>(p, acc, m0, n0, wm, wn, l31, h);
+  }
+}
+
+#define RAW_BARRIER() do { asm volatile("s_waitcnt lgkmcnt(0)" ::: "memory"); __builtin_amdgcn_s_barrier(); } while (0)
+typedef __attribute__((address_space(3))) unsigned lds_u32;
+template <int EPI>
+DI void gemm_phase_g(const Params& p, char* smem, const bf16_t* A, int lda, const bf16_t* Wt, int K, int nM, int nN) {
+  const int tid = opaque_tid(), lane = tid & 63, w = tid >> 6, l31 = lane & 31, h = lane >> 5;
+  const int wm = w >> 1, wn = w & 1;
+  constexpr int STAGE = 24576;
+  const int nk = K >> 5;
+  const int xcd = blockIdx.x & 7;
+  const int total = (nM >> 3) * nN, start = blockIdx.x >> 3, step = gridDim.x >> 3;
+  const int rip = lane >> 2, gch = (lane & 3) ^ ((lane >> 4) & 3);
+  const int fsw = (l31 >> 2) & 3;
+  const int lo0 = (l31 >> 4) * 1024 + (l31 & 15) * 64 + ((h ^ fsw) * 16);
+  const int lo1 = (l31 >> 4) * 1024 + (l31 & 15) * 64 + (((2 + h) ^ fsw) * 16);
+  const int wuni = __builtin_amdgcn_readfirstlane(w);
+  const unsigned ldsA = (unsigned)(size_t)smem + (unsigned)(wm * 4096);
+  const unsigned ldsB = (unsigned)(size_t)smem + 8192u + (unsigned)(wn * 8192);
+  for (int j = start; j < total; j += step) {
+    const int g = j / (8 * nN), r8 = j % (8 * nN);
+    const int nt = r8 >> 3, mt = xcd * (nM >> 3) + g * 8 + (r8 & 7);
+    const int m0 = mt * 128, n0 = nt * 256;
+    const bf16_t* srcA0 = A + (size_t)(m0 + 16 * w + rip) * lda + gch * 8;
+    const bf16_t* srcB0 = Wt + (size_t)(n0 + 16 * w + rip) * K + gch * 8;
+    f32x16 acc[2][4];
+#pragma unroll
+    for (int i = 0; i < 2; ++i)
+#pragma unroll
+      for (int jn = 0; jn < 4; ++jn)
+#pragma unroll
+        for (int r = 0; r < 16; ++r) acc[i][jn][r] = 0.f;
+#define GLDS_STEP(kt_, st_) do { \
+      char* sb_ = smem + (st_) * STAGE + wuni * 1024; \
+      _Pragma("unroll") for (int i_ = 0; i_ < 2; ++i_) \
+        __builtin_amdgcn_global_load_lds((const unsigned*)(srcA0 + (size_t)(64 * i_) * lda + (kt_) * 32), (lds_u32*)(sb_ + i_ * 4096), 16, 0, 0); \
+      _Pragma("unroll") for (int i_ = 0; i_ < 4; ++i_) \
+        __builtin_amdgcn_global_load_lds((const unsigned*)(srcB0 + (size_t)(64 * i_) * K + (kt_) * 32), (lds_u32*)(sb_ + 8192 + i_ * 4096), 16, 0, 0); \
+    } while (0)
+    GLDS_STEP(0, 0);
+    GLDS_STEP(1, 1);
+    int st = 0;
+    for (int kt = 0; kt < nk; ++kt) {
+      if (kt + 1 < nk) asm volatile("s_waitcnt vmcnt(6)" ::: "memory");
+      else asm volatile("s_waitcnt vmcnt(0)" ::: "memory");
+      RAW_BARRIER();
+      if (kt + 2 < nk) { const int st2 = (st >= 1) ? st - 1 : 2; GLDS_STEP(kt + 2, st2); }
+      const unsigned sa = ldsA + st * STAGE, sbb = ldsB + st * STAGE;
+      bf16x8 fa0, fa1, fb0, fb1, fb2, fb3, ga0, ga1, gb0, gb1, gb2, gb3;
+      asm volatile(
+          "ds_read_b128 %0, %12\n\tds_read_b128 %1, %12 offset:2048\n\t"
+          "ds_read_b128 %2, %13\n\tds_read_b128 %3, %13 offset:2048\n\tds_read_b128 %4, %13 offset:4096\n\tds_read_b128 %5, %13 offset:6144\n\t"
+          "ds_read_b128 %6, %14\n\tds_read_b128 %7, %14 offset:2048\n\t"
+          "ds_read_b128 %8, %15\n\tds_read_b128 %9, %15 offset:2048\n\tds_read_b128 %10, %15 offset:4096\n\tds_read_b128 %11, %15 offset:6144\n\t"
+          "s_waitcnt lgkmcnt(6)"
+          : "=&v"(fa0), "=&v"(fa1), "=&v"(fb0), "=&v"(fb1), "=&v"(fb2), "=&v"(fb3),
+            "=&v"(ga0), "=&v"(ga1), "=&v"(gb0), "=&v"(gb1), "=&v"(gb2), "=&v"(gb3)
+          : "v"(sa + lo0), "v"(sbb + lo0), "v"(sa + lo1), "v"(sbb + lo1)
+          : "memory");
+      __builtin_amdgcn_s_setprio(1);
+      acc[0][0] = mfma32(fa0, fb0, acc[0][0]); acc[1][0] = mfma32(fa1, fb0, acc[1][0]);
+      acc[0][1] = mfma32(fa0, fb1, acc[0][1]); acc[1][1] = mfma32(fa1, fb1, acc[1][1]);
+      acc[0][2] = mfma32(fa0, fb2, acc[0][2]); acc[1][2] = mfma32(fa1, fb2, acc[1][2]);
+      acc[0][3] = mfma32(fa0, fb3, acc[0][3]); acc[1][3] = mfma32(fa1, fb3, acc[1][3]);
+      asm volatile("s_waitcnt lgkmcnt(0)" : "+v"(ga0), "+v"(ga1), "+v"(gb0), "+v"(gb1), "+v"(gb2), "+v"(gb3) : : "memory");
+      acc[0][0] = mfma32(ga0, gb0, acc[0][0]); acc[1][0] = mfma32(ga1, gb0, acc[1][0]);
+      acc[0][1] = mfma32(ga0, gb1, acc[0][1]); acc[1][1] = mfma32(ga1, gb1, acc[1][1]);
+      acc[0][2] = mfma32(ga0, gb2, acc[0][2]); acc[1][2] = mfma32(ga1, gb2, acc[1][2]);
+      acc[0][3] = mfma32(ga0, gb3, acc[0][3]); acc[1][3] = mfma32(ga1, gb3, acc[1][3]);
+      __builtin_amdgcn_s_setprio(0);
+      st = (st == 2) ? 0 : st + 1;
+    }
+    __syncthreads();
+#undef GLDS_STEP
+    gemm_epilogue<EPI, 4>(p, acc, m0, n0, wm, wn, l31, h);
+  }
+}
+
+template <int DQK, int NMAP, int DV, int KIND, bool PREFETCH, bool AUG, bool FAST>
+DI void attn_tiles(char* smem, int tid, const bf16_t* Kp, int ldk, const bf16_t* Vt, int ldv, int kt0, int kt1,
+                   unsigned long long tm0, unsigned long long tm1, unsigned long long tm2, unsigned long long tm3,
+                   const int* posk, const float* pmm, float slope2, float pq, int qidx, float qmin,
+                   const bf16x8 (&qf)[NMAP][DQK / 16], bf16x8 qaugP,
+                   f32x16 (&O)[NMAP][DV / 32], float (&mrun)[NMAP], float (&lrun)[NMAP]) {
+  constexpr bool USEMASK = (KIND == 0);
+  constexpr bool LSUM = (KIND == 0) && AUG && FAST;
+  constexpr bool SEQM = ((KIND == 1) && FAST);
+  constexpr bool QLDS = (KIND == 0);
+  constexpr bool POS = (!AUG) && (KIND == 0 || KIND == 2);
+  constexpr int KAUG = (KIND == 0) ? 16 : 0;
+  constexpr bool KSHARE = (KIND == 1);
+  constexpr int KD = KSHARE ? DQK : NMAP * DQK;
+  constexpr int KROW = KD + KAUG + 8, VROW = 72;
+  constexpr int KBYTES = 64 * KROW * 2, VBYTES = DV * VROW * 2, BUFBYTES = KBYTES + VBYTES + 512;
+  constexpr int CH = KD / 8, KCH = CH / 4, VCH = DV / 32;
   constexpr int NKS = DQK / 16, NDB = DV / 32;
-  const int tid = opaque_tid(), lane = tid & 63, w = tid >> 6, l31 = lane & 31, h = lane >> 5;
-
-  bf16x8 qf[NMAP][NKS];
-  {
-    const bf16_t* qrow = Qp + (size_t)(32 * w + l31) * ldq;
-#pragma unroll
-    for (int m = 0; m < NMAP; ++m)
-#pragma unroll
-      for (int ks = 0; ks < NKS; ++ks) qf[m][ks] = *(const bf16x8*)(qrow + m * DQK + ks * 16 + 8 * h);
-  }
-  float pq = 0.f;
-  if (KIND == 0 || KIND == 2) pq = (float)posq[32 * w + l31];
-  const int qidx = q0idx + 32 * w + l31;
-
-  f32x16 O[NMAP][NDB];
-  float mrun[NMAP], lrun[NMAP];
-#pragma unroll
-  for (int m = 0; m < NMAP; ++m) {
-#pragma unroll
-    for (int db = 0; db < NDB; ++db)
-#pragma unroll
-      for (int r = 0; r < 16; ++r) O[m][db][r] = 0.f;
-    if (KIND == 2) { mrun[m] = sink2; lrun[m] = (h == 0) ? 1.f : 0.f; }
-    else { mrun[m] = -1e30f; lrun[m] = 0.f; }
-  }
-
-  u32x4 kreg[KCH], vreg[VCH]; float pkreg = 0.f;
-#define LOAD_REGS(kt_) do { \
-    _Pragma("unroll") for (int i_ = 0; i_ < KCH; ++i_) { int c_ = tid + 256 * i_, row_ = c_ / CH, ch_ = c_ % CH; kreg[i_] = *(const u32x4*)(Kp + (size_t)((kt_) * 64 + row_) * ldk + ch_ * 8); } \
-    _Pragma("unroll") for (int i_ = 0; i_ < VCH; ++i_) { int c_ = tid + 256 * i_, row_ = c_ >> 3, ch_ = c_ & 7; vreg[i_] = *(const u32x4*)(Vt + (size_t)row_ * ldv + (kt_) * 64 + ch_ * 8); } \
-    if (KIND == 0 || KIND == 2) { pkreg = (float)posk[(kt_) * 64 + (tid & 63)]; } } while (0)
+  const int lane = tid & 63, l31 = lane & 31, h = lane >> 5;
+
+  u32x4 kreg[KCH], vreg[VCH]; float pkreg = 0.f, kmnreg = 0.f;
+#define LOAD_REGS(kt_) do { int tl_ = tid; if (KIND == 1) asm volatile("" : "+v"(tl_));   \
+    _Pragma("unroll") for (int i_ = 0; i_ < KCH; ++i_) { int c_ = tl_ + 256 * i_, row_ = c_ / CH, ch_ = c_ % CH; kreg[i_] = *(const u32x4*)(Kp + (size_t)((kt_) * 64 + row_) * ldk + ch_ * 8); } \
+    _Pragma("unroll") for (int i_ = 0; i_ < VCH; ++i_) { int c_ = tl_ + 256 * i_, row_ = c_ >> 3, ch_ = c_ & 7; vreg[i_] = *(const u32x4*)(Vt + (size_t)row_ * ldv + (kt_) * 64 + ch_ * 8); } \
+    if (POS || AUG) { pkreg = (float)posk[(kt_) * 64 + (tid & 63)]; } \
+    if (AUG) { kmnreg = pmm[2 * (kt_)]; } } while (0)
 #define COPY_TILE(kt_) do { \
     bf16_t* Ks_ = (bf16_t*)smem; bf16_t* Vs_ = (bf16_t*)(smem + KBYTES); \
     _Pragma("unroll") for (int i0_ = 0; i0_ < KCH; i0_ += 4) { \
@@ -369,41 +552,114 @@
       __builtin_amdgcn_sched_barrier(0); } \
     _Pragma("unroll") for (int i_ = 0; i_ < VCH; ++i_) { int c_ = tid + 256 * i_, row_ = c_ >> 3, ch_ = c_ & 7; u32x4 t_ = *(const u32x4*)(Vt + (size_t)row_ * ldv + (kt_) * 64 + ch_ * 8); *(u32x4*)(Vs_ + row_ * VROW + ch_ * 8) = t_; } \
     } while (0)
-#define STORE_REGS(buf_) do { \
+#define STORE_REGS(buf_) do { int ts_ = tid; if (KIND == 1) asm volatile("" : "+v"(ts_)); \
     char* base_ = smem + (buf_) * BUFBYTES; \
     bf16_t* Ks_ = (bf16_t*)base_; bf16_t* Vs_ = (bf16_t*)(base_ + KBYTES); float* Ps_ = (float*)(base_ + KBYTES + VBYTES); \
-    _Pragma("unroll") for (int i_ = 0; i_ < KCH; ++i_) { int c_ = tid + 256 * i_, row_ = c_ / CH, ch_ = c_ % CH; *(u32x4*)(Ks_ + row_ * KROW + ch_ * 8) = kreg[i_]; } \
-    _Pragma("unroll") for (int i_ = 0; i_ < VCH; ++i_) { int c_ = tid + 256 * i_, row_ = c_ >> 3, ch_ = c_ & 7; *(u32x4*)(Vs_ + row_ * VROW + ch_ * 8) = vreg[i_]; } \
-    if (KIND == 0 || KIND == 2) { if (tid < 64) Ps_[tid] = pkreg; } } while (0)
+    _Pragma("unroll") for (int i_ = 0; i_ < KCH; ++i_) { int c_ = ts_ + 256 * i_, row_ = c_ / CH, ch_ = c_ % CH; *(u32x4*)(Ks_ + row_ * KROW + ch_ * 8) = kreg[i_]; } \
+    _Pragma("unroll") for (int i_ = 0; i_ < VCH; ++i_) { int c_ = ts_ + 256 * i_, row_ = c_ >> 3, ch_ = c_ & 7; *(u32x4*)(Vs_ + row_ * VROW + ch_ * 8) = vreg[i_]; } \
+    if (POS) { if (tid < 64) Ps_[tid] = pkreg; } \
+    if (AUG) { if (tid < 64) { \
+        const float b_ = slope2 * (pkreg - kmnreg); const float bh_ = frombf(tobf(b_)), bm_ = frombf(tobf(b_ - bh_)), bl_ = frombf(tobf(b_ - bh_ - bm_)); \
+        const float c_ = (kmnreg <= qmin) ? -slope2 * (qmin - kmnreg) : slope2 * (qmin - kmnreg); \
+        const float ch_ = frombf(tobf(c_)), cm_ = frombf(tobf(c_ - ch_)), cl_ = frombf(tobf(c_ - ch_ - cm_)); \
+        uint32_t on2_ = 0x3f803f80u, zz2_ = 0u; asm volatile("" : "+v"(on2_), "+v"(zz2_));     \
+        u32x4 a0_, a1_; a0_[0] = on2_; a0_[1] = pack2(1.f, bh_); a0_[2] = pack2(bm_, bl_); a0_[3] = on2_; \
+        a1_[0] = pack2(1.f, ch_); a1_[1] = pack2(cm_, cl_); a1_[2] = zz2_; a1_[3] = zz2_; \
+        *(u32x4*)(Ks_ + tid * KROW + KD) = a0_; *(u32x4*)(Ks_ + tid * KROW + KD + 8) = a1_; \
+        if (tid == 0) Ps_[64] = kmnreg; } } } while (0)
+
+  int ntiles, glin = kt0, gword = 0; unsigned long long gcur = tm0;
+  if (USEMASK) ntiles = __builtin_popcountll(tm0) + __builtin_popcountll(tm1) + __builtin_popcountll(tm2) + __builtin_popcountll(tm3);
+  else ntiles = kt1 - kt0;
+#define NEXT_TILE(dst_) do { if (USEMASK) { \
+      while (gcur == 0ull && gword < 3) { ++gword; gcur = (gword == 1) ? tm1 : ((gword == 2) ? tm2 : tm3); } \
+      dst_ = gword * 64 + (int)__builtin_ctzll(gcur); gcur &= gcur - 1ull; } else { dst_ = glin++; } } while (0)
+  if (ntiles <= 0) return;
+  int ktc; NEXT_TILE(ktc);
 
   __syncthreads();
-  if (PREFETCH) { LOAD_REGS(kt0); STORE_REGS(0); } else { COPY_TILE(kt0); }
+  f32x16 Lacc[NMAP]; bf16x8 aones = {0, 0, 0, 0, 0, 0, 0, 0};
+  if (LSUM) {
+    uint32_t on_ = (l31 == 0) ? 0x3f803f80u : 0u; asm volatile("" : "+v"(on_));
+    u32x4 ou; ou[0] = ou[1] = ou[2] = ou[3] = on_; aones = __builtin_bit_cast(bf16x8, ou);
+#pragma unroll
+    for (int m = 0; m < NMAP; ++m) {
+      const float lt = lrun[m] + __shfl_xor(lrun[m], 32);
+#pragma unroll
+      for (int r = 0; r < 16; ++r) Lacc[m][r] = 0.f;
+      Lacc[m][0] = h ? 0.f : lt;
+      lrun[m] = 0.f;
+    }
+  }
+  bool seeded = false;
+  if (AUG) {
+    seeded = (__builtin_amdgcn_ballot_w64(mrun[0] < -1e29f) == 0ull);
+    if (seeded) {
+#pragma unroll
+      for (int m = 0; m < NMAP; ++m) {
+        const float nm = -mrun[m];
+        const float nh = frombf(tobf(nm)), nmd = frombf(tobf(nm - nh)), nl = frombf(tobf(nm - nh - nmd));
+        uint32_t* qap = (uint32_t*)(smem + 2 * BUFBYTES + 128 * 72 * 2 + m * 4096 + tid * 16);
+        if (h) qap[0] = pack2(nl, 1.f); else qap[3] = pack2(nh, nmd);
+      }
+    }
+  }
+  if (PREFETCH) { LOAD_REGS(ktc); STORE_REGS(0); } else { COPY_TILE(ktc); }
   __syncthreads();
 
 #pragma unroll 1
-  for (int kt = kt0; kt < kt1; ++kt) {
-    const int cur = PREFETCH ? ((kt - kt0) & 1) : 0;
-    const bool more = (kt + 1 < kt1);
-    if (PREFETCH && more) LOAD_REGS(kt + 1);
+  for (int it = 0; it < ntiles; ++it) {
+    const int cur = PREFETCH ? (it & 1) : 0;
+    const bool more = (it + 1 < ntiles);
+    int ktn = ktc;
+    if (more) NEXT_TILE(ktn);
+    if (PREFETCH && more) LOAD_REGS(ktn);
     {
       const char* base = smem + cur * BUFBYTES;
       const bf16_t* Ks = (const bf16_t*)base; const bf16_t* Vs = (const bf16_t*)(base + KBYTES); const float* Ps = (const float*)(base + KBYTES + VBYTES);
-#pragma unroll
-      for (int m = 0; m < NMAP; ++m) {
-        f32x16 S[2];
+      const float cbias = 0.f; uint32_t sgn = 0u;
+      if (AUG) {
+        const float kmn = Ps[64];
+        const bool left = (kmn <= qmin);
+        sgn = (left || h) ? 0u : 0x80008000u;
+      }
+#pragma unroll
+      for (int mm = 0; mm < (SEQM ? NMAP : 1); ++mm) {
+      const int mlo = SEQM ? mm : 0, mhi = SEQM ? mm + 1 : NMAP;
+      f32x16 SS[NMAP][2];
+#pragma unroll
+      for (int m = mlo; m < mhi; ++m) {
 #pragma unroll
         for (int mb = 0; mb < 2; ++mb)
 #pragma unroll
-          for (int r = 0; r < 16; ++r) S[mb][r] = 0.f;
+          for (int r = 0; r < 16; ++r) SS[m][mb][r] = 0.f;
 #pragma unroll
         for (int ks = 0; ks < NKS; ++ks) {
-          bf16x8 a0 = *(const bf16x8*)(Ks + (l31) * KROW + m * DQK + ks * 16 + 8 * h);
-          bf16x8 a1 = *(const bf16x8*)(Ks + (32 + l31) * KROW + m * DQK + ks * 16 + 8 * h);
-          S[0] = mfma32(a0, qf[m][ks], S[0]);
-          S[1] = mfma32(a1, qf[m][ks], S[1]);
+          bf16x8 a0 = *(const bf16x8*)(Ks + (l31) * KROW + (KSHARE ? 0 : m * DQK) + ks * 16 + 8 * h);
+          bf16x8 a1 = *(const bf16x8*)(Ks + (32 + l31) * KROW + (KSHARE ? 0 : m * DQK) + ks * 16 + 8 * h);
+          bf16x8 qv;
+          if (QLDS) qv = *(const bf16x8*)((const bf16_t*)(smem + 2 * BUFBYTES) + ((tid >> 6) * 32 + l31) * 72 + m * DQK + ks * 16 + 8 * h);
+          else if (KSHARE && m == 1) qv = *(const bf16x8*)((const bf16_t*)(smem + 2 * BUFBYTES) + ((tid >> 6) * 32 + l31) * (DQK + 8) + ks * 16 + 8 * h);
+          else qv = qf[m][ks];
+          SS[m][0] = mfma32(a0, qv, SS[m][0]);
+          SS[m][1] = mfma32(a1, qv, SS[m][1]);
           if ((ks & 1) == 1) __builtin_amdgcn_sched_barrier(0);
         }
-        if (KIND == 0 || KIND == 2) {
+        if (AUG) {
+          bf16x8 a0 = *(const bf16x8*)(Ks + (l31) * KROW + KD + 8 * h);
+          bf16x8 a1 = *(const bf16x8*)(Ks + (32 + l31) * KROW + KD + 8 * h);
+          u32x4 qu = *(const u32x4*)(smem + 2 * BUFBYTES + 128 * 72 * 2 + m * 4096 + tid * 16);
+          qu[0] ^= sgn; qu[1] ^= sgn; qu[2] ^= sgn;
+          const bf16x8 qa = __builtin_bit_cast(bf16x8, qu);
+          SS[m][0] = mfma32(a0, qa, SS[m][0]);
+          SS[m][1] = mfma32(a1, qa, SS[m][1]);
+        }
+        __builtin_amdgcn_sched_barrier(0);
+      }
+#pragma unroll
+      for (int m = mlo; m < mhi; ++m) {
+        f32x16 (&S)[2] = SS[m];
+        if (POS) {
 #pragma unroll
           for (int mb = 0; mb < 2; ++mb)
 #pragma unroll
@@ -414,7 +670,7 @@
                 const float pkv = (i == 0) ? pk4.x : (i == 1) ? pk4.y : (i == 2) ? pk4.z : pk4.w;
                 float s = S[mb][4 * g + i] - slope2 * fabsf(pq - pkv);
                 if (KIND == 2) {
-                  int kidx = kt * 64 + mb * 32 + 8 * g + 4 * h + i;
+                  int kidx = ktc * 64 + mb * 32 + 8 * g + 4 * h + i;
                   int dd = kidx - qidx; dd = dd < 0 ? -dd : dd;
                   if (dd > 128) s = -1e30f;
                 }
@@ -424,24 +680,69 @@
         }
         __builtin_amdgcn_sched_barrier(0);
         float mx = S[0][0];
-#pragma unroll
-        for (int mb = 0; mb < 2; ++mb)
-#pragma unroll
-          for (int r = 0; r < 16; ++r) mx = fmaxf(mx, S[mb][r]);
-        mx = fmaxf(mx, __shfl_xor(mx, 32));
-        const float mnew = fmaxf(mrun[m], mx);
-        const float alpha = fexp2(mrun[m] - mnew);
-        mrun[m] = mnew;
+        if (!FAST) {
+#pragma unroll
+          for (int mb = 0; mb < 2; ++mb)
+#pragma unroll
+            for (int r = 0; r < 16; ++r) mx = fmaxf(mx, S[mb][r]);
+        }
         float rs = 0.f;
-#pragma unroll
-        for (int mb = 0; mb < 2; ++mb)
-#pragma unroll
-          for (int r = 0; r < 16; ++r) { float pv = fexp2(S[mb][r] - mnew); S[mb][r] = pv; rs += pv; }
-        lrun[m] = lrun[m] * alpha + rs;
-#pragma unroll
-        for (int db = 0; db < NDB; ++db)
-#pragma unroll
-          for (int r = 0; r < 16; ++r) O[m][db][r] *= alpha;
+        if (FAST) {
+#pragma unroll
+          for (int mb = 0; mb < 2; ++mb)
+#pragma unroll
+            for (int r = 0; r < 16; ++r) {
+              float pv = fexp2(S[mb][r]); S[mb][r] = pv; if (!LSUM) rs += pv;
+              if ((r & 7) == 7) __builtin_amdgcn_sched_barrier(0);
+            }
+        } else if (AUG) {
+          mx = half_max(mx) + cbias;
+          bool fix = false; float dlt = 0.f;
+          if (it == 0 && !seeded) { dlt = mx; mrun[m] = mx; fix = true; }
+          else if (__builtin_amdgcn_ballot_w64(mx > 0.f) != 0ull) {
+            dlt = fmaxf(mx, 0.f);
+            const float alpha = fexp2(-dlt);
+            mrun[m] += dlt;
+            lrun[m] *= alpha;
+#pragma unroll
+            for (int db = 0; db < NDB; ++db)
+#pragma unroll
+              for (int r = 0; r < 16; ++r) O[m][db][r] *= alpha;
+            fix = true;
+          }
+          if (fix) {
+#pragma unroll
+            for (int mb = 0; mb < 2; ++mb)
+#pragma unroll
+              for (int r = 0; r < 16; ++r) S[mb][r] -= dlt;
+            const float nm = -mrun[m];
+            const float nh = frombf(tobf(nm)), nmd = frombf(tobf(nm - nh)), nl = frombf(tobf(nm - nh - nmd));
+            uint32_t* qap = (uint32_t*)(smem + 2 * BUFBYTES + 128 * 72 * 2 + m * 4096 + tid * 16);
+            if (h) qap[0] = pack2(nl, 1.f); else qap[3] = pack2(nh, nmd);
+          }
+#pragma unroll
+          for (int mb = 0; mb < 2; ++mb)
+#pragma unroll
+            for (int r = 0; r < 16; ++r) { float pv = fexp2(S[mb][r]); S[mb][r] = pv; rs += pv; }
+        } else {
+          mx = half_max(mx) + cbias;
+          if (__builtin_amdgcn_ballot_w64(mx > mrun[m]) != 0ull) {
+            const float mnew = fmaxf(mrun[m], mx);
+            const float alpha = fexp2(mrun[m] - mnew);
+            mrun[m] = mnew;
+            lrun[m] *= alpha;
+#pragma unroll
+            for (int db = 0; db < NDB; ++db)
+#pragma unroll
+              for (int r = 0; r < 16; ++r) O[m][db][r] *= alpha;
+          }
+          const float msub = mrun[m] - cbias;
+#pragma unroll
+          for (int mb = 0; mb < 2; ++mb)
+#pragma unroll
+            for (int r = 0; r < 16; ++r) { float pv = fexp2(S[mb][r] - msub); S[mb][r] = pv; rs += pv; }
+        }
+        lrun[m] += rs;
         bf16x8 pf[4];
 #pragma unroll
         for (int mb = 0; mb < 2; ++mb)
@@ -452,6 +753,10 @@
             u[2] = pack2(S[mb][8 * s + 4], S[mb][8 * s + 5]); u[3] = pack2(S[mb][8 * s + 6], S[mb][8 * s + 7]);
             pf[mb * 2 + s] = __builtin_bit_cast(bf16x8, u);
           }
+        if (LSUM) {
+#pragma unroll
+          for (int kk = 0; kk < 4; ++kk) Lacc[m] = mfma32(aones, pf[kk], Lacc[m]);
+        }
 #pragma unroll
         for (int db = 0; db < NDB; ++db) {
 #pragma unroll
@@ -462,20 +767,122 @@
           __builtin_amdgcn_sched_barrier(0);
         }
       }
+      }
     }
     if (PREFETCH) {
       if (more) STORE_REGS(cur ^ 1);
       __syncthreads();
     } else {
       __syncthreads();
-      if (more) { COPY_TILE(kt + 1); __syncthreads(); }
-    }
-  }
-
+      if (more) { COPY_TILE(ktn); __syncthreads(); }
+    }
+    ktc = ktn;
+  }
+  if (LSUM) {
+#pragma unroll
+    for (int m = 0; m < NMAP; ++m) lrun[m] = h ? 0.f : Lacc[m][0];
+  }
+}
+#undef NEXT_TILE
+#undef LOAD_REGS
+#undef COPY_TILE
+#undef STORE_REGS
+
+template <int DQK, int NMAP, int DV, int KIND, bool PREFETCH, bool FAST>
+DI bool attn_unit(char* smem, const bf16_t* Qp, int ldq, const bf16_t* Kp, int ldk, const bf16_t* Vt, int ldv,
+                  int kt0, int kt1, const int* posq, const int* posk, const float* pmm, float slope2, float sink2, int q0idx,
+                  float lam, const float* headg, float outscale, bf16_t* Op, int ldo) {
+  constexpr int NKS = DQK / 16, NDB = DV / 32;
+  const int tid = opaque_tid(), lane = tid & 63, w = tid >> 6, l31 = lane & 31, h = lane >> 5;
+  constexpr bool KSHARE = (KIND == 1);
+  const int qr = KSHARE ? (64 * w + l31) : (32 * w + l31);
+
+  bf16x8 qf[NMAP][NKS];
+  {
+    const bf16_t* qrow = Qp + (size_t)qr * ldq;
+#pragma unroll
+    for (int m = 0; m < NMAP; ++m)
+#pragma unroll
+      for (int ks = 0; ks < NKS; ++ks) qf[m][ks] = *(const bf16x8*)(qrow + (KSHARE ? (size_t)(32 * m) * ldq : (size_t)(m * DQK)) + ks * 16 + 8 * h);
+  }
+  float pq = 0.f;
+  if (KIND == 0 || KIND == 2) pq = (float)posq[qr];
+  const int qidx = q0idx + qr;
+
+  f32x16 O[NMAP][NDB];
+  float mrun[NMAP], lrun[NMAP];
+#pragma unroll
+  for (int m = 0; m < NMAP; ++m) {
+#pragma unroll
+    for (int db = 0; db < NDB; ++db)
+#pragma unroll
+      for (int r = 0; r < 16; ++r) O[m][db][r] = 0.f;
+    if (KIND == 2) { mrun[m] = sink2; lrun[m] = (h == 0) ? (FAST ? fexp2(sink2) : 1.f) : 0.f; }
+    else { mrun[m] = -1e30f; lrun[m] = 0.f; }
+  }
+
+  bf16x8 qz = {0, 0, 0, 0, 0, 0, 0, 0};
+  if (KSHARE) {
+    constexpr int BUFB1 = 64 * (DQK + 8) * 2 + DV * 72 * 2 + 512;
+    bf16_t* Qs = (bf16_t*)(smem + 2 * BUFB1) + (w * 32 + l31) * (DQK + 8);
+#pragma unroll
+    for (int ks = 0; ks < NKS; ++ks) { *(bf16x8*)(Qs + ks * 16 + 8 * h) = qf[NMAP - 1][ks]; qf[NMAP - 1][ks] = qz; }
+  }
+  if (KIND == 0) {
+    {
+      constexpr int BUFB0 = 64 * (NMAP * DQK + 16 + 8) * 2 + DV * 72 * 2 + 512;
+      bf16_t* Qs = (bf16_t*)(smem + 2 * BUFB0) + (w * 32 + l31) * 72;
+#pragma unroll
+      for (int m = 0; m < NMAP; ++m)
+#pragma unroll
+        for (int ks = 0; ks < NKS; ++ks) { *(bf16x8*)(Qs + m * DQK + ks * 16 + 8 * h) = qf[m][ks]; qf[m][ks] = qz; }
+    }
+    float bmin = fminf((float)posq[lane], (float)posq[lane + 64]), bmax = fmaxf((float)posq[lane], (float)posq[lane + 64]);
+#pragma unroll
+    for (int o = 32; o >= 1; o >>= 1) { bmin = fminf(bmin, __shfl_xor(bmin, o)); bmax = fmaxf(bmax, __shfl_xor(bmax, o)); }
+    unsigned long long mix[4];
+#pragma unroll
+    for (int j = 0; j < 4; ++j) {
+      const int t = j * 64 + lane;
+      const float kmn = pmm[2 * t], kmx = pmm[2 * t + 1];
+      mix[j] = __builtin_amdgcn_ballot_w64((kmx > bmin) && (kmn < bmax));
+    }
+    const float a = -slope2 * (pq - bmin);
+    const float ah = frombf(tobf(a)), am = frombf(tobf(a - ah)), al = frombf(tobf(a - ah - am));
+    u32x4 up;
+    if (h) { up[0] = pack2(0.f, 1.f); up[1] = pack2(1.f, 1.f); up[2] = 0u; up[3] = 0u; }
+    else   { up[0] = pack2(ah, am); up[1] = pack2(al, 1.f); up[2] = pack2(1.f, 1.f); up[3] = 0u; }
+    {
+      constexpr int BUFB0 = 64 * (NMAP * DQK + 16 + 8) * 2 + DV * 72 * 2 + 512;
+#pragma unroll
+      for (int m = 0; m < NMAP; ++m) *(u32x4*)(smem + 2 * BUFB0 + 128 * 72 * 2 + m * 4096 + tid * 16) = up;
+    }
+    const bf16x8 qaugP = qz;
+    attn_tiles<DQK, NMAP, DV, KIND, PREFETCH, false, false>(smem, tid, Kp, ldk, Vt, ldv, kt0, kt1, mix[0], mix[1], mix[2], mix[3],
+                                                     posk, pmm, slope2, pq, qidx, bmin, qf, qz, O, mrun, lrun);
+    attn_tiles<DQK, NMAP, DV, KIND, PREFETCH, true, FAST>(smem, tid, Kp, ldk, Vt, ldv, kt0, kt1, ~mix[0], ~mix[1], ~mix[2], ~mix[3],
+                                                    posk, pmm, slope2, pq, qidx, bmin, qf, qaugP, O, mrun, lrun);
+  } else {
+    attn_tiles<DQK, NMAP, DV, KIND, PREFETCH, false, FAST>(smem, tid, Kp, ldk, Vt, ldv, kt0, kt1, 0ull, 0ull, 0ull, 0ull,
+                                                     posk, pmm, slope2, pq, qidx, 0.f, qf, qz, O, mrun, lrun);
+  }
+
+  if (FAST) {
+    bool bad = false;
+#pragma unroll
+    for (int m = 0; m < NMAP; ++m) { const float lt = lrun[m] + __shfl_xor(lrun[m], 32); bad = bad || !(lt > 9.0e-13f && lt < 1.0e18f); }
+    __shared__ unsigned sflag[4];
+    const unsigned long long bm = __builtin_amdgcn_ballot_w64(bad);
+    if (lane == 0) sflag[w] = (bm != 0ull) ? 1u : 0u;
+    __syncthreads();
+    const unsigned anybad = sflag[0] | sflag[1] | sflag[2] | sflag[3];
+    __syncthreads();
+    if (anybad) return true;
+  }
   float inv[NMAP];
 #pragma unroll
   for (int m = 0; m < NMAP; ++m) { float lt = lrun[m] + __shfl_xor(lrun[m], 32); inv[m] = 1.f / lt; }
-  bf16_t* orow = Op + (size_t)(32 * w + l31) * ldo;
+  bf16_t* orow = Op + (size_t)qr * ldo;
   if (KIND == 0) {
     float ss = 0.f;
 #pragma unroll
@@ -499,24 +906,23 @@
       }
   } else {
 #pragma unroll
-    for (int db = 0; db < NDB; ++db)
-#pragma unroll
-      for (int g = 0; g < 4; ++g) {
-        int dv = db * 32 + 8 * g + 4 * h;
-        uint2 u; u.x = pack2(O[0][db][4 * g] * inv[0], O[0][db][4 * g + 1] * inv[0]);
-        u.y = pack2(O[0][db][4 * g + 2] * inv[0], O[0][db][4 * g + 3] * inv[0]);
-        *(uint2*)(orow + dv) = u;
-      }
-  }
-}
-
-#undef LOAD_REGS
-#undef COPY_TILE
-#undef STORE_REGS
+    for (int m = 0; m < (KSHARE ? NMAP : 1); ++m)
+#pragma unroll
+      for (int db = 0; db < NDB; ++db)
+#pragma unroll
+        for (int g = 0; g < 4; ++g) {
+          int dv = db * 32 + 8 * g + 4 * h;
+          uint2 u; u.x = pack2(O[m][db][4 * g] * inv[m], O[m][db][4 * g + 1] * inv[m]);
+          u.y = pack2(O[m][db][4 * g + 2] * inv[m], O[m][db][4 * g + 3] * inv[m]);
+          *(uint2*)(orow + (size_t)(32 * m) * ldo + dv) = u;
+        }
+  }
+  return false;
+}
 DI void phase_rows_init_or_res3(const Params& p, int l, bool init, char* smem) {
   const int tid_ = opaque_tid(); const int lane = tid_ & 63, w = tid_ >> 6;
   bf16_t* H = (bf16_t*)(p.ws + OFF_H);
-  const float* Y = (const float*)(p.ws + OFF_Y);
+  const bf16_t* Y = (const bf16_t*)(p.ws + OFF_Y);
   const int nl = init ? 0 : l + 1;
   for (int row = blockIdx.x * 4 + w; row < NTOK; row += gridDim.x * 4) {
     size_t ro = (size_t)row * 1024;
@@ -524,6 +930,15 @@
     else if (l < DEPTH - 1) row_op<true, true>(p.xres + ro, Y + ro, p.g_ffn_post + l * 1024, p.xres + ro, p.g_mix_pre + (l + 1) * 1024, H + ro, lane);
     else row_op<true, false>(p.xres + ro, Y + ro, p.g_ffn_post + l * 1024, p.xres + ro, nullptr, nullptr, lane);
   }
+  if (init) {
+    float* PMM = (float*)(p.ws + OFF_SM + 3 * MiB);
+    for (int t = blockIdx.x * 4 + w; t < NTOK / 64; t += gridDim.x * 4) {
+      float v = (float)p.pos[t * 64 + lane]; float mn = v, mx = v;
+#pragma unroll
+      for (int o = 32; o >= 1; o >>= 1) { mn = fminf(mn, __shfl_xor(mn, o)); mx = fmaxf(mx, __shfl_xor(mx, o)); }
+      if (lane == 0) { PMM[2 * t] = mn; PMM[2 * t + 1] = mx; }
+    }
+  }
   if (nl < DEPTH) {
     bf16_t* MEMN = (bf16_t*)(p.ws + OFF_SM);
     for (int row = blockIdx.x * 4 + w; row < 512; row += gridDim.x * 4) {
@@ -537,7 +952,7 @@
 DI void phase_rows_res(const Params& p, const float* xsrc, const float* gpost, const float* gnext) {
   const int tid_ = opaque_tid(); const int lane = tid_ & 63, w = tid_ >> 6;
   bf16_t* H = (bf16_t*)(p.ws + OFF_H);
-  const float* Y = (const float*)(p.ws + OFF_Y);
+  const bf16_t* Y = (const bf16_t*)(p.ws + OFF_Y);
   for (int row = blockIdx.x * 4 + w; row < NTOK; row += gridDim.x * 4) {
     size_t ro = (size_t)row * 1024;
     row_op<true, true>(xsrc + ro, Y + ro, gpost, p.xres + ro, gnext, H + ro, lane);
@@ -586,28 +1001,52 @@
   const bf16_t* VtA = (const bf16_t*)(p.ws + OFF_Y + 72 * MiB);
   const bf16_t* VtB = (const bf16_t*)(p.ws + OFF_Y + 88 * MiB);
   const bf16_t* VtC = (const bf16_t*)(p.ws + OFF_Y + 104 * MiB);
+  const float* PMM = (const float*)(p.ws + OFF_SM + 3 * MiB);
   const float* lp = p.diff_lambda + l * 128;
   float d0 = 0.f, d1 = 0.f;
   for (int i = 0; i < 32; ++i) { d0 += lp[i] * lp[32 + i]; d1 += lp[64 + i] * lp[96 + i]; }
-  const float lam_init = 0.8f - 0.6f * expf(-0.3f * (float)l);
-  const float lam = expf(d0) - expf(d1) + lam_init;
+  const float lam_init = __uint_as_float(__builtin_amdgcn_readfirstlane(__float_as_uint(0.8f - 0.6f * expf(-0.3f * (float)l))));
+  const float lam = __uint_as_float(__builtin_amdgcn_readfirstlane(__float_as_uint(expf(d0) - expf(d1) + lam_init)));
   const int b = xcd >> 2, head = xcd & 3;
   if (ATT_SEL & 1) {
     const float slope2 = exp2f(-8.f * (float)(9 + head) / 12.f) * LOG2E;
-    for (int qb = slot; qb < 128; qb += nslots) {
+    unsigned failA = 0u; int ia = 0;
+    for (int qb = slot; qb < 128; qb += nslots, ++ia) {
       const size_t t0 = (size_t)b * SEQ + qb * 128;
-      attn_unit<32, 2, 64, 0, true>(smem, PROJ + t0 * 2048 + head * 64, 2048, PROJ + (size_t)b * SEQ * 2048 + 256 + head * 64, 2048,
-                                    VtA + (size_t)(b * 4 + head) * 64 * SEQ, SEQ, 0, SEQ / 64, p.pos + t0, p.pos + (size_t)b * SEQ, slope2, 0.f, qb * 128,
+      const bool rd = attn_unit<32, 2, 64, 0, true, true>(smem, PROJ + t0 * 2048 + head * 64, 2048, PROJ + (size_t)b * SEQ * 2048 + 256 + head * 64, 2048,
+                                    VtA + (size_t)(b * 4 + head) * 64 * SEQ, SEQ, 0, SEQ / 64, p.pos + t0, p.pos + (size_t)b * SEQ, PMM + b * 512, slope2, 0.f, qb * 128,
                                     lam, p.diff_head_g + l * 64, 1.f - lam_init, MIX + t0 * 1024 + head * 64, 1024);
-    }
-  }
-  if (ATT_SEL & 2) for (int qb = slot; qb < 128; qb += nslots) {
-    const size_t t0 = (size_t)b * SEQ + qb * 128;
-    attn_unit<96, 1, 64, 1, true>(smem, QB + t0 * 384 + head * 96, 384, KB + (size_t)b * SEQ * 384 + head * 96, 384,
-                                  VtB + (size_t)(b * 4 + head) * 64 * SEQ, SEQ, 0, SEQ / 64, nullptr, nullptr, 0.f, 0.f, qb * 128,
-                                  0.f, nullptr, 1.f, MIX + t0 * 1024 + 256 + head * 64, 1024);
-  }
-  if (ATT_SEL & 4) for (int j = slot; j < 256; j += nslots) {
+      if (rd) failA |= 1u << ia;
+    }
+    ia = 0;
+    for (int qb = slot; qb < 128; qb += nslots, ++ia) {
+      if (!((failA >> ia) & 1u)) continue;
+      const size_t t0 = (size_t)b * SEQ + qb * 128;
+      (void)attn_unit<32, 2, 64, 0, true, false>(smem, PROJ + t0 * 2048 + head * 64, 2048, PROJ + (size_t)b * SEQ * 2048 + 256 + head * 64, 2048,
+                                    VtA + (size_t)(b * 4 + head) * 64 * SEQ, SEQ, 0, SEQ / 64, p.pos + t0, p.pos + (size_t)b * SEQ, PMM + b * 512, slope2, 0.f, qb * 128,
+                                    lam, p.diff_head_g + l * 64, 1.f - lam_init, MIX + t0 * 1024 + head * 64, 1024);
+    }
+  }
+  if (ATT_SEL & 2) {
+    unsigned failB = 0u; int ib = 0;
+    for (int qb = slot; qb < 64; qb += nslots, ++ib) {
+      const size_t t0 = (size_t)b * SEQ + qb * 256;
+      const bool rd = attn_unit<96, 2, 64, 1, true, true>(smem, QB + t0 * 384 + head * 96, 384, KB + (size_t)b * SEQ * 384 + head * 96, 384,
+                                    VtB + (size_t)(b * 4 + head) * 64 * SEQ, SEQ, 0, SEQ / 64, nullptr, nullptr, nullptr, 0.f, 0.f, qb * 256,
+                                    0.f, nullptr, 1.f, MIX + t0 * 1024 + 256 + head * 64, 1024);
+      if (rd) failB |= 1u << ib;
+    }
+    ib = 0;
+    for (int qb = slot; qb < 64; qb += nslots, ++ib) {
+      if (!((failB >> ib) & 1u)) continue;
+      const size_t t0 = (size_t)b * SEQ + qb * 256;
+      (void)attn_unit<96, 2, 64, 1, true, false>(smem, QB + t0 * 384 + head * 96, 384, KB + (size_t)b * SEQ * 384 + head * 96, 384,
+                                    VtB + (size_t)(b * 4 + head) * 64 * SEQ, SEQ, 0, SEQ / 64, nullptr, nullptr, nullptr, 0.f, 0.f, qb * 256,
+                                    0.f, nullptr, 1.f, MIX + t0 * 1024 + 256 + head * 64, 1024);
+    }
+  }
+  unsigned failC = 0u; int ic = 0;
+  if (ATT_SEL & 4) for (int j = slot; j < 256; j += nslots, ++ic) {
     const int hq = (xcd & 3) * 2 + (j >> 7), qb = j & 127, kvh = hq >> 2;
     const size_t t0 = (size_t)b * SEQ + qb * 128;
     const float slope2 = exp2f(-8.f * (float)(hq + 1) / 12.f) * LOG2E;
@@ -615,8 +1054,23 @@
     int kt0 = 2 * qb - 2, kt1 = 2 * qb + 4;
     if (kt0 < 0) kt0 = 0;
     if (kt1 > SEQ / 64) kt1 = SEQ / 64;
-    attn_unit<64, 1, 64, 2, true>(smem, PROJ + t0 * 2048 + 1184 + hq * 64, 2048, PROJ + (size_t)b * SEQ * 2048 + 1696 + kvh * 64, 2048,
-                                  VtC + (size_t)(b * 2 + kvh) * 64 * SEQ, SEQ, kt0, kt1, p.pos + t0, p.pos + (size_t)b * SEQ, slope2, sink2, qb * 128,
+    const bool rd = attn_unit<64, 1, 64, 2, true, true>(smem, PROJ + t0 * 2048 + 1184 + hq * 64, 2048, PROJ + (size_t)b * SEQ * 2048 + 1696 + kvh * 64, 2048,
+                                  VtC + (size_t)(b * 2 + kvh) * 64 * SEQ, SEQ, kt0, kt1, p.pos + t0, p.pos + (size_t)b * SEQ, nullptr, slope2, sink2, qb * 128,
+                                  0.f, nullptr, 1.f, MIX + t0 * 1024 + 512 + hq * 64, 1024);
+    if (rd) failC |= 1u << ic;
+  }
+  ic = 0;
+  if (ATT_SEL & 4) for (int j = slot; j < 256; j += nslots, ++ic) {
+    if (!((failC >> ic) & 1u)) continue;
+    const int hq = (xcd & 3) * 2 + (j >> 7), qb = j & 127, kvh = hq >> 2;
+    const size_t t0 = (size_t)b * SEQ + qb * 128;
+    const float slope2 = exp2f(-8.f * (float)(hq + 1) / 12.f) * LOG2E;
+    const float sink2 = p.swa_sinks[l * 8 + hq] * LOG2E;
+    int kt0 = 2 * qb - 2, kt1 = 2 * qb + 4;
+    if (kt0 < 0) kt0 = 0;
+    if (kt1 > SEQ / 64) kt1 = SEQ / 64;
+    (void)attn_unit<64, 1, 64, 2, true, false>(smem, PROJ + t0 * 2048 + 1184 + hq * 64, 2048, PROJ + (size_t)b * SEQ * 2048 + 1696 + kvh * 64, 2048,
+                                  VtC + (size_t)(b * 2 + kvh) * 64 * SEQ, SEQ, kt0, kt1, p.pos + t0, p.pos + (size_t)b * SEQ, nullptr, slope2, sink2, qb * 128,
                                   0.f, nullptr, 1.f, MIX + t0 * 1024 + 512 + hq * 64, 1024);
   }
 }
@@ -628,12 +1082,23 @@
   const bf16_t* KX = (const bf16_t*)(p.ws + OFF_SM + 1 * MiB);
   const bf16_t* VtX = (const bf16_t*)(p.ws + OFF_SM + 2 * MiB);
   const int b = xcd >> 2, head = xcd & 3;
-  for (int j = slot; j < 512; j += nslots) {
+  unsigned failX = 0u; int ix = 0;
+  for (int j = slot; j < 256; j += nslots, ++ix) {
     const int dvh = j >> 7, qb = j & 127;
     const size_t t0 = (size_t)b * SEQ + qb * 128;
-    attn_unit<256, 1, 64, 3, false>(smem, QX + t0 * 1024 + head * 256, 1024, KX + (size_t)b * 256 * 1024 + head * 256, 1024,
-                                     VtX + ((size_t)(b * 4 + head) * 256 + dvh * 64) * 256, 256, 0, 4, nullptr, nullptr, 0.f, 0.f, 0,
-                                     0.f, nullptr, 1.f, OX + t0 * 1024 + head * 256 + dvh * 64, 1024);
+    const bool rd = attn_unit<256, 1, 128, 3, false, true>(smem, QX + t0 * 1024 + head * 256, 1024, KX + (size_t)b * 256 * 1024 + head * 256, 1024,
+                                     VtX + ((size_t)(b * 4 + head) * 256 + dvh * 128) * 256, 256, 0, 4, nullptr, nullptr, nullptr, 0.f, 0.f, 0,
+                                     0.f, nullptr, 1.f, OX + t0 * 1024 + head * 256 + dvh * 128, 1024);
+    if (rd) failX |= 1u << ix;
+  }
+  ix = 0;
+  for (int j = slot; j < 256; j += nslots, ++ix) {
+    if (!((failX >> ix) & 1u)) continue;
+    const int dvh = j >> 7, qb = j & 127;
+    const size_t t0 = (size_t)b * SEQ + qb * 128;
+    (void)attn_unit<256, 1, 128, 3, false, false>(smem, QX + t0 * 1024 + head * 256, 1024, KX + (size_t)b * 256 * 1024 + head * 256, 1024,
+                                     VtX + ((size_t)(b * 4 + head) * 256 + dvh * 128) * 256, 256, 0, 4, nullptr, nullptr, nullptr, 0.f, 0.f, 0,
+                                     0.f, nullptr, 1.f, OX + t0 * 1024 + head * 256 + dvh * 128, 1024);
   }
 }
 
@@ -645,7 +1110,7 @@
   const int l = (ph - 1) / 13, s = (ph - 1) % 13;
   switch (s) {
     case 0:
-      gemm_phase<EPI_PROJ>(p, smem, H, 1024, W + WO_IN, 1024, 256, 16, 1);
+      gemm_phase_g<EPI_PROJ>(p, smem, H, 1024, W + WO_IN, 1024, 256, 8);
       gemm_phase<EPI_XKV>(p, smem, (const bf16_t*)(p.ws + OFF_SM), 1024, W + WO_XKV, 1024, 4, 16, 0);
       break;
     case 1: phase_rows_mla(p, l); break;
@@ -654,14 +1119,14 @@
       gemm_phase<EPI_KVUP>(p, smem, (const bf16_t*)(p.ws + OFF_Y) + 256, 384, W + WO_KVUP, 128, 256, 4, 1);
       break;
     case 3: phase_attn(p, l, smem); break;
-    case 4: gemm_phase<EPI_F32>(p, smem, BIG + (size_t)64 * MiB, 1024, W + WO_OUT, 1024, 256, 8, 1); break;
+    case 4: gemm_phase_g<EPI_F32>(p, smem, BIG + (size_t)64 * MiB, 1024, W + WO_OUT, 1024, 256, 4); break;
     case 5: phase_rows_res(p, l == 0 ? p.x_in : p.xres, p.g_mix_post + l * 1024, p.g_x_pre + l * 1024); break;
-    case 6: gemm_phase<EPI_XQ>(p, smem, H, 1024, W + WO_XQ, 1024, 256, 8, 1); break;
+    case 6: gemm_phase_g<EPI_XQ>(p, smem, H, 1024, W + WO_XQ, 1024, 256, 4); break;
     case 7: phase_xattn(p, smem); break;
-    case 8: gemm_phase<EPI_F32>(p, smem, BIG + (size_t)32 * MiB, 1024, W + WO_XO, 1024, 256, 8, 1); break;
+    case 8: gemm_phase_g<EPI_F32>(p, smem, BIG + (size_t)32 * MiB, 1024, W + WO_XO, 1024, 256, 4); break;
     case 9: phase_rows_res(p, p.xres, p.g_x_post + l * 1024, p.g_ffn_pre + l * 1024); break;
-    case 10: gemm_phase<EPI_SWIGLU>(p, smem, H, 1024, W + WO_FI, 1024, 256, 44, 1); break;
-    case 11: gemm_phase<EPI_F32>(p, smem, BIG, DFF, W + WO_FO, DFF, 256, 8, 1); break;
+    case 10: gemm_phase_g<EPI_SWIGLU>(p, smem, H, 1024, W + WO_FI, 1024, 256, 22); break;
+    case 11: gemm_phase_g<EPI_F32>(p, smem, BIG, DFF, W + WO_FO, DFF, 256, 4); break;
     case 12: phase_rows_init_or_res3(p, l, false, smem); break;
   }
 }
@@ -670,10 +1135,30 @@
 
 __global__ void __launch_bounds__(NTHREADS, 2) fwd_megakernel(Params p) {
   __shared__ __attribute__((aligned(16))) char smem[SMEM_BYTES];
+  __shared__ uint4 xb_words;
   cg::grid_group grid = cg::this_grid();
+  if (threadIdx.x == 0) xb_words = make_uint4(0u, 0u, 0u, 0u);
+  __syncthreads();
+  XcdBarrier xb = xcd_barrier_post((unsigned*)(p.ws + OFF_BAR), (volatile LAS unsigned*)&xb_words);
   for (int ph = p.phase_begin; ph < p.phase_end; ++ph) {
-    run_phase(p, ph, smem);
-    if (ph + 1 < p.phase_end) grid.sync();
+    {
+#if defined(__HIP_DEVICE_COMPILE__)
+      typedef const Params __attribute__((address_space(4)))* KargPtr;
+      KargPtr pp = (KargPtr)__builtin_amdgcn_kernarg_segment_ptr();
+      asm volatile("" : "+s"(pp));
+      const Params q = *pp;
+#else
+      const Params q = p;
+#endif
+      run_phase(q, ph, smem);
+#if PROBE_DUP
+      if (ph > 0 && ((PROBE_DUP >> ((ph - 1) % 13)) & 1)) { __syncthreads(); run_phase(q, ph, smem); }
+#endif
+    }
+    if (ph + 1 < p.phase_end) {
+      if (ph == p.phase_begin) grid.sync();
+      else xcd_barrier(xb);
+    }
   }
 }
 
@@ -701,6 +1186,7 @@
   p.g_ffn_post = (const float*)d_in[21]; p.w_ffn_in = (const float*)d_in[22]; p.w_ffn_out = (const float*)d_in[23];
   p.xres = (float*)d_out; p.ws = (char*)d_ws;
 #if SINGLE_LAUNCH
+  hipMemsetAsync((char*)d_ws + OFF_BAR, 0, XCD_BAR_WORDS * sizeof(unsigned), stream);
   p.phase_begin = 0; p.phase_end = NPHASES;
   void* args[] = {&p};
   hipError_t e = hipLaunchCooperativeKernel((void*)fwd_megakernel, dim3(grid_blocks), dim3(NTHREADS), args, 0, stream);
```
